# Kernel optimization log

Measured on AMD Instinct MI355X. Metric: run time of the kernel, lower is better.

The kernel has to match this reference:

```python
import jax, jax.numpy as jnp
from jax import lax
import numpy as np


D_MODEL = 1024
BATCH = 16
SEQ = 2048
DEPTH = 1

ATT_HEADS = 8
ATT_HEAD_DIM = 64
IDX_HEADS = 8
IDX_DIM = 64
TOPK_MAX = 256
Q_BLOCK = 128
ML_HEADS = 4
ML_HEAD_DIM = 128
ML_CHUNK = 64
CONV_WIDTH = 4
D_FF = 4 * D_MODEL
PLE_DIM = 256
ROPE_THETA = 10000.0
LN_EPS = 1e-5
DEEPNORM_ALPHA = (2.0 * DEPTH) ** 0.25
DEEPNORM_BETA = (8.0 * DEPTH) ** -0.25
IDX_W_SCALE = (IDX_HEADS ** -0.5) * (IDX_DIM ** -0.5)

ATT_W = ATT_HEADS * ATT_HEAD_DIM
IDX_QW = IDX_HEADS * IDX_DIM
ML_W = ML_HEADS * ML_HEAD_DIM
SPLIT_SPEC = (
    ('att_q', ATT_W), ('att_k', ATT_HEAD_DIM), ('att_v', ATT_HEAD_DIM),
    ('idx_q', IDX_QW), ('idx_k', IDX_DIM), ('idx_w', IDX_HEADS),
    ('ml_q', ML_W), ('ml_k', ML_W), ('ml_v', ML_W),
    ('ml_i', ML_HEADS), ('ml_f', ML_HEADS), ('ml_o', ML_W),
    ('gate_a', D_MODEL), ('gate_b', D_MODEL),
)
SPLIT_NAMES = tuple(n for n, _ in SPLIT_SPEC)
SPLIT_OFFSETS = tuple(int(o) for o in np.cumsum([w for _, w in SPLIT_SPEC])[:-1])
W_IN_COLS = sum(w for _, w in SPLIT_SPEC)


def layer_norm(x, g, b):
    xf = x.astype(jnp.float32)
    mu = jnp.mean(xf, axis=-1, keepdims=True)
    var = jnp.mean(jnp.square(xf - mu), axis=-1, keepdims=True)
    y = (xf - mu) * lax.rsqrt(var + LN_EPS) * g.astype(jnp.float32) + b.astype(jnp.float32)
    return y.astype(x.dtype)


def rope_tables(positions, dim):
    inv_freq = 1.0 / (ROPE_THETA ** (jnp.arange(0, dim, 2, dtype=jnp.float32) / dim))
    ang = positions.astype(jnp.float32)[..., None] * inv_freq
    return jnp.cos(ang), jnp.sin(ang)


def apply_rope(x, cos, sin):
    xf = x.astype(jnp.float32)
    x1, x2 = jnp.split(xf, 2, axis=-1)
    c = cos[:, :, None, :]
    s = sin[:, :, None, :]
    return jnp.concatenate([x1 * c - x2 * s, x2 * c + x1 * s], axis=-1).astype(x.dtype)


def dsa_attention(q, k, v, qi, ki, wi):
    B, S = q.shape[0], q.shape[1]
    k_sel = min(TOPK_MAX, S // 4)
    nb = S // Q_BLOCK
    kv = jnp.concatenate([k, v], axis=-1)
    ki32 = ki.astype(jnp.float32)
    key_pos = jnp.arange(S)

    def to_blocks(a):
        return jnp.moveaxis(a.reshape((B, nb, Q_BLOCK) + a.shape[2:]), 1, 0)

    def block(args):
        qb, qib, wb, t0 = args
        tq = t0 + jnp.arange(Q_BLOCK)
        causal = key_pos[None, :] <= tq[:, None]
        logits = jnp.einsum('bthd,bsd->bths', qib.astype(jnp.float32), ki32)
        score = jnp.einsum('bths,bth->bts', jax.nn.relu(logits), wb.astype(jnp.float32) * IDX_W_SCALE)
        score = jnp.where(causal[None], score, -jnp.inf)
        _, idx = lax.top_k(score, k_sel)
        kvg = jax.vmap(lambda a, i: a[i])(kv, idx)
        kg, vg = jnp.split(kvg, 2, axis=-1)
        valid = idx <= tq[None, :, None]
        s = jnp.einsum('bthd,btkd->bthk', qb, kg).astype(jnp.float32) * (ATT_HEAD_DIM ** -0.5)
        s = jnp.where(valid[:, :, None, :], s, -jnp.inf)
        pr = jax.nn.softmax(s, axis=-1)
        return jnp.einsum('bthk,btkd->bthd', pr.astype(vg.dtype), vg)

    out = lax.map(block, (to_blocks(q), to_blocks(qi), to_blocks(wi), jnp.arange(nb) * Q_BLOCK))
    return jnp.moveaxis(out, 0, 1).reshape(B, S, ATT_W)


def causal_dwconv(x, w, b):
    C = x.shape[-1]
    y = lax.conv_general_dilated(x, w[:, None, :], window_strides=(1,), padding=[(CONV_WIDTH - 1, 0)],
                                 dimension_numbers=('NWC', 'WIO', 'NWC'), feature_group_count=C)
    return y + b


def mlstm(q, k, v, i_pre, f_pre):
    B, S, H, d = q.shape
    L = ML_CHUNK
    nc = S // L

    def chunks4(a):
        return a.astype(jnp.float32).reshape(B, nc, L, H, d).transpose(1, 0, 3, 2, 4)

    def chunks3(a):
        return a.astype(jnp.float32).reshape(B, nc, L, H).transpose(1, 0, 3, 2)

    log_f = jax.nn.log_sigmoid(f_pre.astype(jnp.float32))
    tril = jnp.tril(jnp.ones((L, L), dtype=bool))

    def step(carry, xs):
        C, n, m = carry
        qc, kc, vc, ic, lfc = xs
        b = jnp.cumsum(lfc, axis=-1)
        dmat = b[..., :, None] - b[..., None, :] + ic[..., None, :]
        dmat = jnp.where(tril, dmat, -jnp.inf)
        inter = b + m[..., None]
        m_row = jnp.maximum(jnp.max(dmat, axis=-1), inter)
        w_intra = jnp.exp(dmat - m_row[..., None])
        w_inter = jnp.exp(inter - m_row)
        s = jnp.einsum('bhld,bhsd->bhls', qc, kc) * w_intra
        num = w_inter[..., None] * jnp.einsum('bhld,bhde->bhle', qc, C) + jnp.einsum('bhls,bhse->bhle', s, vc)
        den = w_inter * jnp.einsum('bhld,bhd->bhl', qc, n) + jnp.sum(s, axis=-1)
        h = num / jnp.maximum(jnp.abs(den), jnp.exp(-m_row))[..., None]
        b_last = b[..., -1]
        g = b_last[..., None] - b + ic
        m_new = jnp.maximum(b_last + m, jnp.max(g, axis=-1))
        w_k = jnp.exp(g - m_new[..., None])
        decay = jnp.exp(b_last + m - m_new)
        C = decay[..., None, None] * C + jnp.einsum('bhs,bhsd,bhse->bhde', w_k, kc, vc)
        n = decay[..., None] * n + jnp.einsum('bhs,bhsd->bhd', w_k, kc)
        return (C, n, m_new), h

    init = (jnp.zeros((B, H, d, d), jnp.float32), jnp.zeros((B, H, d), jnp.float32), jnp.zeros((B, H), jnp.float32))
    _, hs = lax.scan(step, init, (chunks4(q), chunks4(k), chunks4(v), chunks3(i_pre), chunks3(log_f)))
    return hs.transpose(1, 0, 3, 2, 4).reshape(B, S, H, d)


def head_norm(h, g):
    mu = jnp.mean(h, axis=-1, keepdims=True)
    var = jnp.mean(jnp.square(h - mu), axis=-1, keepdims=True)
    return (h - mu) * lax.rsqrt(var + LN_EPS) * g.astype(jnp.float32).reshape(ML_HEADS, ML_HEAD_DIM)


def setup_inputs(seed: int = 0) -> dict:
    key = jax.random.key(seed)
    ks = jax.random.split(key, 24)
    f32 = jnp.float32
    nrm = lambda k, shape, scale: jax.random.normal(k, shape, f32) * scale
    offsets = jax.random.randint(ks[2], (BATCH,), 0, 4096, dtype=jnp.int32)
    positions = offsets[:, None] + jnp.arange(SEQ, dtype=jnp.int32)[None, :]
    b_f = jnp.broadcast_to(jnp.linspace(3.0, 6.0, ML_HEADS, dtype=f32), (DEPTH, ML_HEADS))
    return {
        'x': nrm(ks[0], (BATCH, SEQ, D_MODEL), 1.0),
        'p': nrm(ks[1], (DEPTH, BATCH, SEQ, PLE_DIM), 1.0),
        'positions': positions,
        'w_in': nrm(ks[3], (DEPTH, D_MODEL, W_IN_COLS), D_MODEL ** -0.5),
        'conv_w': nrm(ks[4], (DEPTH, CONV_WIDTH, 2 * ML_W), CONV_WIDTH ** -0.5),
        'conv_b': nrm(ks[5], (DEPTH, 2 * ML_W), 0.01),
        'b_igate': nrm(ks[6], (DEPTH, ML_HEADS), 0.1),
        'b_fgate': b_f + nrm(ks[7], (DEPTH, ML_HEADS), 0.1),
        'ml_norm_g': 1.0 + nrm(ks[8], (DEPTH, ML_W), 0.02),
        'w_up_a': nrm(ks[9], (DEPTH, ATT_W, D_MODEL), ATT_W ** -0.5),
        'w_up_b': nrm(ks[10], (DEPTH, ML_W, D_MODEL), ML_W ** -0.5),
        'w_out': nrm(ks[11], (DEPTH, D_MODEL, D_MODEL), D_MODEL ** -0.5 * DEEPNORM_BETA),
        'ln1_g': 1.0 + nrm(ks[12], (DEPTH, D_MODEL), 0.02),
        'ln1_b': nrm(ks[13], (DEPTH, D_MODEL), 0.02),
        'w_ff1': nrm(ks[14], (DEPTH, D_MODEL, D_FF), D_MODEL ** -0.5),
        'w_ff2': nrm(ks[15], (DEPTH, D_FF, D_MODEL), D_FF ** -0.5 * DEEPNORM_BETA),
        'w_ple_gate': nrm(ks[16], (DEPTH, D_MODEL, D_MODEL), D_MODEL ** -0.5),
        'w_ple_proj': nrm(ks[17], (DEPTH, PLE_DIM, D_MODEL), PLE_DIM ** -0.5 * DEEPNORM_BETA),
        'ln2_g': 1.0 + nrm(ks[18], (DEPTH, D_MODEL), 0.02),
        'ln2_b': nrm(ks[19], (DEPTH, D_MODEL), 0.02),
    }


def reference(x, p, positions, w_in, conv_w, conv_b, b_igate, b_fgate, ml_norm_g, w_up_a, w_up_b, w_out,
              ln1_g, ln1_b, w_ff1, w_ff2, w_ple_gate, w_ple_proj, ln2_g, ln2_b):
    B, S, _ = x.shape
    cos_a, sin_a = rope_tables(positions, ATT_HEAD_DIM)
    cos_i, sin_i = rope_tables(positions, IDX_DIM)
    h = x
    for l in range(DEPTH):
        parts = dict(zip(SPLIT_NAMES, jnp.split(h @ w_in[l], SPLIT_OFFSETS, axis=-1)))
        q_a = apply_rope(parts['att_q'].reshape(B, S, ATT_HEADS, ATT_HEAD_DIM), cos_a, sin_a)
        k_a = apply_rope(parts['att_k'][:, :, None, :], cos_a, sin_a)[:, :, 0]
        q_i = apply_rope(parts['idx_q'].reshape(B, S, IDX_HEADS, IDX_DIM), cos_i, sin_i)
        k_i = apply_rope(parts['idx_k'][:, :, None, :], cos_i, sin_i)[:, :, 0]
        y_a = dsa_attention(q_a, k_a, parts['att_v'], q_i, k_i, parts['idx_w'])
        qk = jax.nn.silu(causal_dwconv(jnp.concatenate([parts['ml_q'], parts['ml_k']], axis=-1), conv_w[l], conv_b[l]))
        mq, mk = jnp.split(qk, 2, axis=-1)
        mq = mq.reshape(B, S, ML_HEADS, ML_HEAD_DIM)
        mk = mk.reshape(B, S, ML_HEADS, ML_HEAD_DIM) * (ML_HEAD_DIM ** -0.5)
        mv = parts['ml_v'].reshape(B, S, ML_HEADS, ML_HEAD_DIM)
        hm = mlstm(mq, mk, mv, parts['ml_i'] + b_igate[l], parts['ml_f'] + b_fgate[l])
        hm = head_norm(hm, ml_norm_g[l]).reshape(B, S, ML_W).astype(x.dtype)
        y_b = jax.nn.sigmoid(parts['ml_o']) * hm
        merged = jax.nn.sigmoid(parts['gate_a']) * (y_a @ w_up_a[l]) + jax.nn.sigmoid(parts['gate_b']) * (y_b @ w_up_b[l])
        h = layer_norm(DEEPNORM_ALPHA * h + merged @ w_out[l], ln1_g[l], ln1_b[l])
        ff = jnp.square(jax.nn.relu(h @ w_ff1[l])) @ w_ff2[l]
        r = DEEPNORM_ALPHA * h + ff
        r = r + jax.nn.sigmoid(r @ w_ple_gate[l]) * (p[l] @ w_ple_proj[l])
        h = layer_norm(r, ln2_g[l], ln2_b[l])
    return h
```

## Files before the change

kernel.hip:

```cpp
#include <hip/hip_runtime.h>
#include <hip/hip_cooperative_groups.h>
#include <cstdio>
#include <cstdint>
namespace cg = cooperative_groups;
#define MK_ONE 1
namespace pg8 {
#define PG8_LAS __attribute__((address_space(3)))
typedef unsigned short bf16_t;
typedef short bf16x8 __attribute__((ext_vector_type(8)));
typedef float f32x4 __attribute__((ext_vector_type(4)));
typedef unsigned u32x4 __attribute__((ext_vector_type(4)));
constexpr int BM = 256, BK = 64, HALF = 128, HTB = HALF * BK * 2  , STAGE_BYTES = 8 * HTB, NXCD = 8, WGM = 8;

__host__ __device__ __forceinline__ int lds_byte(int r, int c) { const int st = (r >> 4) * 2 + (c >> 5), rr = r & 15, cc = c & 31, ob = rr * 64 + cc * 2; return st * 1024 + (ob ^ (((ob >> 9) & 1) << 5)); }
__host__ __device__ __forceinline__ void stage_rc(int b, int& R, int& C) { const int st = b / 1024, sb = b % 1024, swz = sb ^ (((sb >> 9) & 1) << 5); R = (st >> 1) * 16 + swz / 64; C = (st & 1) * 32 + (swz % 64) / 2; }
__host__ __device__ __forceinline__ int perm32(int rho) { const int n = rho >> 4, i = rho & 15; return 8 * (i >> 2) + 4 * n + (i & 3); }

struct Unit { int pm, pn; };
struct Gemm { const bf16_t* A; const bf16_t* Bt; int M, N, K; };

struct StaticOrder {
    int nM, nN, nwg, G, c;
    __host__ __device__ void init(int M, int N, int G_, int c_) { nM = M / BM; nN = N / BM; nwg = nM * nN; G = G_; c = c_; }
    __host__ __device__ bool next(int i, Unit& u) const {
        const long L = (long)i * G + c; if (L >= nwg) return false;
        int wgid = (int)L; { const int q = nwg / NXCD, r = nwg % NXCD, xcd = wgid % NXCD, off = wgid / NXCD; wgid = (xcd < r ? xcd * (q + 1) : r * (q + 1) + (xcd - r) * q) + off; }
        const int nig = WGM * nN, gid = wgid / nig, fm = gid * WGM, gsz = (nM - fm) < WGM ? (nM - fm) : WGM;
        u.pm = fm + ((wgid % nig) % gsz); u.pn = (wgid % nig) / gsz; return true;
    }
    __device__ __forceinline__ void a_ready(const Unit&) const {}
    __device__ __forceinline__ void done(const Unit&) const {}
};

__device__ __forceinline__ unsigned cvt_pk_bf16(float lo, float hi) { unsigned r; asm volatile("v_cvt_pk_bf16_f32 %0, %1, %2" : "=v"(r) : "v"(lo), "v"(hi)); return r; }
template <class Epi, class Sched, bool ALIGN_EPI = false, bool SP2 = false>
__device__ __forceinline__ void gemm_phase(PG8_LAS unsigned char* lds, const Gemm g, const Sched& S, const Epi& E) {
    const int tid = threadIdx.x, wid = __builtin_amdgcn_readfirstlane(tid >> 6), lane = tid & 63, wr = wid >> 2, wc = wid & 3, fr = lane & 15, fq = lane >> 4;
    const int K = g.K, nt = K / BK;
    unsigned voffA[2], voffB[2];
#pragma unroll
    for (int i = 0; i < 2; ++i) { int R, C; stage_rc(tid * 16 + i * 8192, R, C); const int Rb = Epi::PERM ? ((R & ~31) + perm32(R & 31)) : R;
        voffA[i] = (unsigned)(R * K + C) * 2u; voffB[i] = (unsigned)(Rb * K + C) * 2u; }
    const size_t kstep = (size_t)(BK * 2);
    const size_t hstep = (size_t)HALF * K * 2;
    const size_t tstep = 2 * hstep;
    const unsigned ldsw = (unsigned)wid * 1024u;
    const int aoff = lds_byte(wr * 64 + fr, fq * 8), boff = lds_byte(wc * 32 + fr, fq * 8);
#define PG8_SA(b, h) (((b) * 2 + (h)) * HTB)
#define PG8_SB(b, h) ((4 + (b) * 2 + (h)) * HTB)
#define PG8_STAGE(bufoff, gbase, voff) do { _Pragma("unroll") for (int _i = 0; _i < 2; ++_i) \
        __builtin_amdgcn_global_load_lds((const unsigned*)((const char*)(gbase) + (voff)[_i]), (PG8_LAS unsigned*)(lds + (bufoff) + ldsw + _i * 8192), 16, 0, 0); } while (0)
#define PG8_LDA(dst, b, h) do { _Pragma("unroll") for (int m = 0; m < 4; ++m) _Pragma("unroll") for (int k = 0; k < 2; ++k) dst[m][k] = *(const PG8_LAS bf16x8*)(lds + PG8_SA(b, h) + aoff + m * 2048 + k * 1024); } while (0)
#define PG8_LDB(dst, b, h) do { _Pragma("unroll") for (int n = 0; n < 2; ++n) _Pragma("unroll") for (int k = 0; k < 2; ++k) dst[n][k] = *(const PG8_LAS bf16x8*)(lds + PG8_SB(b, h) + boff + n * 2048 + k * 1024); } while (0)
#define PG8_MMA(ai, bj, At, Bt) do { __builtin_amdgcn_s_setprio(1); _Pragma("unroll") for (int m = 0; m < 4; ++m) _Pragma("unroll") for (int n = 0; n < 2; ++n) _Pragma("unroll") for (int k = 0; k < 2; ++k) \
        acc[ai][bj][m][n] = __builtin_amdgcn_mfma_f32_16x16x32_bf16(Bt[n][k], At[m][k], acc[ai][bj][m][n], 0, 0, 0); __builtin_amdgcn_s_setprio(0); } while (0)
#define PG8_WAIT_V(n) asm volatile("s_waitcnt vmcnt(" #n ")" ::: "memory")
#define PG8_WAIT_L(n) asm volatile("s_waitcnt lgkmcnt(" #n ")" ::: "memory")
#define PG8_BAR __builtin_amdgcn_s_barrier()
#define PG8_SCHED __builtin_amdgcn_sched_barrier(0)
    Unit cur, nxt; int ui = 0;
    if (!S.next(0, cur)) return;
    f32x4 acc[2][2][4][2];
#pragma unroll
    for (int a = 0; a < 2; ++a)
#pragma unroll
        for (int b = 0; b < 2; ++b)
#pragma unroll
            for (int m = 0; m < 4; ++m)
#pragma unroll
                for (int n = 0; n < 2; ++n) acc[a][b][m][n] = (f32x4){0.f, 0.f, 0.f, 0.f};
    bf16x8 At[4][2], B0[2][2], B1[2][2];
    const char* cA = (const char*)g.A + (size_t)cur.pm * tstep; const char* cB = (const char*)g.Bt + (size_t)cur.pn * tstep;
    S.a_ready(cur);
    if constexpr (SP2) {
        PG8_STAGE(PG8_SB(0, 0), cB, voffB); PG8_STAGE(PG8_SB(0, 1), cB + hstep, voffB); PG8_STAGE(PG8_SA(0, 0), cA, voffA); PG8_STAGE(PG8_SA(0, 1), cA + hstep, voffA);
        if (wr == 1) PG8_BAR;
        PG8_WAIT_V(2); PG8_BAR;
        PG8_STAGE(PG8_SB(1, 0), cB + kstep, voffB); PG8_STAGE(PG8_SA(1, 0), cA + kstep, voffA); PG8_STAGE(PG8_SB(1, 1), cB + hstep + kstep, voffB);
        PG8_WAIT_V(6); PG8_BAR;
    } else {
        PG8_STAGE(PG8_SB(0, 0), cB, voffB); PG8_STAGE(PG8_SA(0, 0), cA, voffA); PG8_STAGE(PG8_SB(0, 1), cB + hstep, voffB); PG8_STAGE(PG8_SA(0, 1), cA + hstep, voffA);
        if (wr == 1) PG8_BAR;
        PG8_WAIT_V(4); PG8_BAR;
        PG8_STAGE(PG8_SB(1, 0), cB + kstep, voffB); PG8_STAGE(PG8_SA(1, 0), cA + kstep, voffA); PG8_STAGE(PG8_SB(1, 1), cB + hstep + kstep, voffB);
        PG8_WAIT_V(6); PG8_BAR;
    }
    for (;;) {
        const bool has_next = S.next(ui + 1, nxt);
        const char* nA = has_next ? (const char*)g.A + (size_t)nxt.pm * tstep : cA; const char* nB = has_next ? (const char*)g.Bt + (size_t)nxt.pn * tstep : cB;
        for (int t = 0; t < nt; t += 2) {
            const bool last = (t == nt - 2);
            const char* a1 = cA + (size_t)(t + 1) * kstep;
            const char* a2 = last ? nA : cA + (size_t)(t + 2) * kstep; const char* b2 = last ? nB : cB + (size_t)(t + 2) * kstep;
            const char* a3 = a2 + kstep; const char* b3 = b2 + kstep;
            if (last && has_next) S.a_ready(nxt);
            if constexpr (SP2) {
            PG8_LDB(B0, 0, 0); PG8_LDB(B1, 0, 1); PG8_SCHED; PG8_LDA(At, 0, 0); PG8_STAGE(PG8_SA(1, 1), a1 + hstep, voffA);
            PG8_WAIT_V(8); PG8_WAIT_L(0); PG8_BAR; PG8_MMA(0, 0, At, B0); PG8_MMA(0, 1, At, B1); PG8_BAR; PG8_SCHED;
            PG8_LDA(At, 0, 1); PG8_STAGE(PG8_SB(0, 0), b2, voffB); PG8_STAGE(PG8_SB(0, 1), b2 + hstep, voffB); PG8_STAGE(PG8_SA(0, 0), a2, voffA);
            PG8_WAIT_V(8); PG8_WAIT_L(0); PG8_BAR; PG8_MMA(1, 0, At, B0); PG8_MMA(1, 1, At, B1); PG8_BAR; PG8_SCHED;
            PG8_LDB(B0, 1, 0); PG8_LDB(B1, 1, 1); PG8_SCHED; PG8_LDA(At, 1, 0); PG8_STAGE(PG8_SA(0, 1), a2 + hstep, voffA);
            PG8_WAIT_V(8); PG8_WAIT_L(0); PG8_BAR; PG8_MMA(0, 0, At, B0); PG8_MMA(0, 1, At, B1); PG8_BAR; PG8_SCHED;
            PG8_LDA(At, 1, 1); PG8_STAGE(PG8_SB(1, 0), b3, voffB); PG8_STAGE(PG8_SB(1, 1), b3 + hstep, voffB); PG8_STAGE(PG8_SA(1, 0), a3, voffA);
            PG8_WAIT_V(8); PG8_WAIT_L(0); PG8_BAR; PG8_MMA(1, 0, At, B0); PG8_MMA(1, 1, At, B1); PG8_BAR; PG8_SCHED;
            } else {
            PG8_LDB(B0, 0, 0); PG8_SCHED; PG8_LDA(At, 0, 0); PG8_STAGE(PG8_SA(1, 1), a1 + hstep, voffA);
            PG8_WAIT_L(8); PG8_BAR; PG8_WAIT_L(0); PG8_MMA(0, 0, At, B0); PG8_BAR; PG8_SCHED;
            PG8_LDB(B1, 0, 1); PG8_STAGE(PG8_SB(0, 0), b2, voffB);
            PG8_BAR; PG8_WAIT_L(0); PG8_MMA(0, 1, At, B1); PG8_BAR;
            PG8_LDA(At, 0, 1); PG8_STAGE(PG8_SA(0, 0), a2, voffA);
            PG8_BAR; PG8_WAIT_L(0); PG8_MMA(1, 0, At, B0); PG8_BAR; PG8_SCHED;
            PG8_STAGE(PG8_SB(0, 1), b2 + hstep, voffB);
            PG8_WAIT_V(6); PG8_BAR; PG8_MMA(1, 1, At, B1); PG8_BAR;
            PG8_LDB(B0, 1, 0); PG8_SCHED; PG8_LDA(At, 1, 0); PG8_STAGE(PG8_SA(0, 1), a2 + hstep, voffA);
            PG8_WAIT_L(8); PG8_BAR; PG8_WAIT_L(0); PG8_MMA(0, 0, At, B0); PG8_BAR; PG8_SCHED;
            PG8_LDB(B1, 1, 1); PG8_STAGE(PG8_SB(1, 0), b3, voffB);
            PG8_BAR; PG8_WAIT_L(0); PG8_MMA(0, 1, At, B1); PG8_BAR;
            PG8_LDA(At, 1, 1); PG8_STAGE(PG8_SA(1, 0), a3, voffA);
            PG8_BAR; PG8_WAIT_L(0); PG8_MMA(1, 0, At, B0); PG8_BAR; PG8_SCHED;
            PG8_STAGE(PG8_SB(1, 1), b3 + hstep, voffB);
            PG8_WAIT_V(6); PG8_BAR; PG8_MMA(1, 1, At, B1); PG8_BAR;
            }
        }
        if constexpr (ALIGN_EPI) { if (wr == 0) PG8_BAR; }
        if constexpr (!Epi::AFTER_DRAIN) { E(acc, cur, wr, wc, fr, fq); S.done(cur); }
        if (!has_next) break;
#pragma unroll
        for (int a = 0; a < 2; ++a)
#pragma unroll
            for (int b = 0; b < 2; ++b)
#pragma unroll
                for (int m = 0; m < 4; ++m)
#pragma unroll
                    for (int n = 0; n < 2; ++n) acc[a][b][m][n] = (f32x4){0.f, 0.f, 0.f, 0.f};
        cur = nxt; cA = nA; cB = nB; ++ui;
        if constexpr (ALIGN_EPI) { if (wr == 1) PG8_BAR; }
    }
    PG8_WAIT_V(0);
    if constexpr (!ALIGN_EPI) { if (wr == 0) PG8_BAR; }
    PG8_BAR;
    if constexpr (Epi::AFTER_DRAIN) { E.fused(acc, cur, wr, wc, fr, fq, lds, wid, lane); S.done(cur); }
#undef PG8_SA
#undef PG8_SB
#undef PG8_STAGE
#undef PG8_LDA
#undef PG8_LDB
#undef PG8_MMA
#undef PG8_WAIT_V
#undef PG8_WAIT_L
#undef PG8_BAR
#undef PG8_SCHED
}
}

#ifndef MK_ONE
#define MK_ONE 1
#endif
#define GAS __attribute__((address_space(1)))
#define LAS __attribute__((address_space(3)))
typedef unsigned short bf16;
typedef short bf16x8 __attribute__((ext_vector_type(8)));
typedef float f32x4 __attribute__((ext_vector_type(4)));
typedef unsigned u32x4 __attribute__((ext_vector_type(4)));
typedef unsigned u32x2 __attribute__((ext_vector_type(2)));

constexpr int NWAVES = 8, NTHR = 512;
constexpr int M = 32768, SEQ = 2048, NB = 16, D = 1024, FF = 4096, PLE = 256;
constexpr int NWIN = 3328, WIN_LD = 5328;
constexpr float LN_EPS = 1e-5f;
constexpr float ALPHA = 1.189207115002721f;
constexpr float IDX_W_SCALE = 0.04419417382415922f;
constexpr float QA_SCALE = 0.125f * 1.4426950408889634f;
constexpr float MLK_SCALE = 0.08838834764831845f;
constexpr int LDS_BYTES = 147456;
constexpr int NPHASE = 12;

constexpr size_t MiB = 1u << 20;
constexpr size_t WS_WIN = 1 * MiB, WS_WGA = 8 * MiB, WS_WGB = 10 * MiB, WS_WUA = 12 * MiB, WS_WUB = 13 * MiB, WS_WOUT = 14 * MiB,
                 WS_WFF1 = 16 * MiB, WS_WFF2 = 24 * MiB, WS_WPG = 32 * MiB, WS_WPP = 34 * MiB;
constexpr size_t WS_COS = 35 * MiB, WS_SIN = 39 * MiB, WS_WI = 43 * MiB, WS_IG = 44 * MiB, WS_LF = 44 * MiB + 512 * 1024;
constexpr size_t WS_KA = 45 * MiB, WS_KI = 49 * MiB, WS_VAT = 53 * MiB;
constexpr size_t WS_BCUM = 57 * MiB, WS_CS = 58 * MiB, WS_MST = 59 * MiB, WS_DN = 60 * MiB, WS_NST = 61 * MiB, WS_CST = 208 * MiB;
constexpr size_t WS_XB = 64 * MiB, WS_PB = 128 * MiB, WS_QA = 144 * MiB, WS_QI = 176 * MiB, WS_MLQK = 208 * MiB, WS_MLV = 272 * MiB,
                 WS_MLO = 304 * MiB, WS_QC = 336 * MiB, WS_DC = 400 * MiB, WS_END = 464 * MiB;
constexpr size_t WS_TMP = 336 * MiB, WS_MRG = 400 * MiB, WS_H1 = 64 * MiB, WS_HF = 144 * MiB, WS_RB = 400 * MiB, WS_PROJ = 144 * MiB;

__device__ __forceinline__ unsigned f2bf(float f) { unsigned u = __builtin_bit_cast(unsigned, f); return (u + 0x7fffu + ((u >> 16) & 1u)) >> 16; }
typedef float f32x2_t __attribute__((ext_vector_type(2)));
typedef __bf16 bf16x2_t __attribute__((ext_vector_type(2)));
__device__ __forceinline__ unsigned pk2(float lo, float hi) { f32x2_t v = {lo, hi}; bf16x2_t b = __builtin_convertvector(v, bf16x2_t); return __builtin_bit_cast(unsigned, b); }
__device__ __forceinline__ float bflo(unsigned w) { return __builtin_bit_cast(float, w << 16); }
__device__ __forceinline__ float bfhi(unsigned w) { return __builtin_bit_cast(float, w & 0xffff0000u); }
__device__ __forceinline__ float sigmoidf_(float x) { return __builtin_amdgcn_rcpf(1.0f + __expf(-x)); }
#define LDS_WAIT() asm volatile("s_waitcnt lgkmcnt(0)" ::: "memory")

__constant__ double INVF[32] = {1.0, 0.7498942093324559, 0.5623413251903491, 0.4216965034285822, 0.31622776601683794, 0.23713737056616552, 0.1778279410038923, 0.1333521432163324,
    0.1, 0.07498942093324558, 0.05623413251903491, 0.042169650342858224, 0.03162277660168379, 0.023713737056616554, 0.01778279410038923, 0.01333521432163324,
    0.01, 0.007498942093324558, 0.005623413251903491, 0.004216965034285823, 0.0031622776601683794, 0.0023713737056616554, 0.0017782794100389228, 0.001333521432163324,
    0.001, 0.0007498942093324559, 0.0005623413251903491, 0.00042169650342858224, 0.00031622776601683794, 0.00023713737056616554, 0.00017782794100389227, 0.0001333521432163324};

struct Args {
    const float* in[20]; float* out; unsigned char* ws; int ph_lo, ph_hi;
};
enum { I_X = 0, I_P, I_POS, I_WIN, I_CONVW, I_CONVB, I_BIG, I_BFG, I_MLNG, I_WUA, I_WUB, I_WOUT, I_LN1G, I_LN1B, I_WFF1, I_WFF2, I_WPG, I_WPP, I_LN2G, I_LN2B };

__device__ __forceinline__ int win_src(int n) {
    if (n < 512) { const int hh = n >> 6, j = n & 63; return hh * 64 + (j >> 1) + 32 * (j & 1); }
    if (n < 1024) { const int mm = n - 512, hh = mm >> 6, j = mm & 63; return 640 + hh * 64 + (j >> 1) + 32 * (j & 1); }
    if (n < 1280) { const int mm = n - 1024;
        if (mm < 64) return 512 + (mm >> 1) + 32 * (mm & 1);
        if (mm < 128) { const int j = mm - 64; return 1152 + (j >> 1) + 32 * (j & 1); }
        if (mm < 192) return 576 + (mm - 128);
        if (mm < 200) return 1216 + (mm - 192);
        if (mm < 204) return 2760 + (mm - 200);
        if (mm < 208) return 2764 + (mm - 204);
        return -1; }
    if (n < 2304) return 1224 + (n - 1280);
    if (n < 2816) return 2248 + (n - 2304);
    return 2768 + (n - 2816);
}

template <class SrcF>
__device__ __forceinline__ void transpose_item(const float* W, int K, int ldw, bf16* WT, int Nrows, LAS float* scr, int item, int lane, SrcF src) {
    const int nblk = Nrows / 32, kb = item / nblk, nb = item % nblk, k0 = 64 * kb, n0 = 32 * nb;
    const int sc = src(n0 + (lane & 31));
#pragma unroll 8
    for (int i = 0; i < 32; ++i) { const int kk = 2 * i + (lane >> 5); scr[kk * 33 + (lane & 31)] = sc >= 0 ? W[(size_t)(k0 + kk) * ldw + sc] : 0.f; }
    LDS_WAIT(); asm volatile("" ::: "memory");
    const int c = lane & 7;
#pragma unroll
    for (int j = 0; j < 4; ++j) { const int n = (lane >> 3) + 8 * j; const LAS float* s = scr + (8 * c) * 33 + n;
        u32x4 o; o.x = pk2(s[0 * 33], s[1 * 33]); o.y = pk2(s[2 * 33], s[3 * 33]); o.z = pk2(s[4 * 33], s[5 * 33]); o.w = pk2(s[6 * 33], s[7 * 33]);
        *(u32x4*)(WT + (size_t)(n0 + n) * K + k0 + 8 * c) = o; }
    LDS_WAIT(); asm volatile("" ::: "memory");
}

struct EpiWin {
    static constexpr bool PERM = true, AFTER_DRAIN = false;
    bf16 *QA, *QI, *KA, *KI, *VAT, *MLQK, *MLV, *MLO; float *WI, *IG, *LF; const float *COS, *SIN, *b_ig, *b_fg;
    __device__ __forceinline__ void operator()(const f32x4 (&acc)[2][2][4][2], const pg8::Unit& u, int wr, int wc, int fr, int fq) const {
        const int pn = u.pn, row0 = u.pm * 256 + wr * 64 + fr;
#pragma unroll
        for (int ai = 0; ai < 2; ++ai)
#pragma unroll
            for (int m = 0; m < 4; ++m) { const int r = row0 + ai * 128 + m * 16;
#pragma unroll
                for (int bj = 0; bj < 2; ++bj) { const int cl = bj * 128 + wc * 32 + 8 * fq; f32x4 v0 = acc[ai][bj][m][0], v1 = acc[ai][bj][m][1];
                    const bool rope = (pn < 4) || (pn == 4 && cl < 128);
                    if (rope) {
                        const int i0 = (cl & 63) >> 1;
                        const f32x4 c = *(const f32x4*)(COS + (unsigned)r * 32 + i0), s = *(const f32x4*)(SIN + (unsigned)r * 32 + i0);
                        const float sc = (pn < 2) ? QA_SCALE : 1.0f;
                        f32x4 o0, o1;
                        o0[0] = (v0[0] * c[0] - v0[1] * s[0]) * sc; o0[1] = (v0[1] * c[0] + v0[0] * s[0]) * sc;
                        o0[2] = (v0[2] * c[1] - v0[3] * s[1]) * sc; o0[3] = (v0[3] * c[1] + v0[2] * s[1]) * sc;
                        o1[0] = (v1[0] * c[2] - v1[1] * s[2]) * sc; o1[1] = (v1[1] * c[2] + v1[0] * s[2]) * sc;
                        o1[2] = (v1[2] * c[3] - v1[3] * s[3]) * sc; o1[3] = (v1[3] * c[3] + v1[2] * s[3]) * sc;
                        bf16* dst;
                        if (pn < 2) dst = QA + (unsigned)r * 512 + pn * 256 + cl;
                        else if (pn < 4) dst = QI + (unsigned)r * 512 + (pn - 2) * 256 + cl;
                        else dst = (cl < 64) ? (KA + (unsigned)r * 64 + cl) : (KI + (unsigned)r * 64 + (cl - 64));
                        u32x4 w; w.x = pk2(o0[0], o0[1]); w.y = pk2(o0[2], o0[3]); w.z = pk2(o1[0], o1[1]); w.w = pk2(o1[2], o1[3]);
                        *(u32x4*)dst = w;
                    } else if (pn == 4) {
                        if (cl < 192) { const int d0 = cl - 128, b = r >> 11, t = r & 2047; bf16* base = VAT + ((unsigned)(b * 64 + d0)) * 2048 + t;
#pragma unroll
                            for (int j = 0; j < 4; ++j) { base[(unsigned)j * 2048] = (bf16)f2bf(v0[j]); base[(unsigned)(j + 4) * 2048] = (bf16)f2bf(v1[j]); } }
                        else if (cl == 192) { *(f32x4*)(WI + (unsigned)r * 8) = v0 * IDX_W_SCALE; *(f32x4*)(WI + (unsigned)r * 8 + 4) = v1 * IDX_W_SCALE; }
                        else if (cl == 200) { f32x4 ig, lf;
#pragma unroll
                            for (int j = 0; j < 4; ++j) { ig[j] = v0[j] + b_ig[j]; const float f = v1[j] + b_fg[j]; lf[j] = fminf(f, 0.f) - log1pf(__expf(-fabsf(f))); }
                            *(f32x4*)(IG + (unsigned)r * 4) = ig; *(f32x4*)(LF + (unsigned)r * 4) = lf; }
                    } else {
                        bf16* dst;
                        if (pn < 9) dst = MLQK + (unsigned)r * 1024 + (pn - 5) * 256 + cl;
                        else if (pn < 11) dst = MLV + (unsigned)r * 512 + (pn - 9) * 256 + cl;
                        else { dst = MLO + (unsigned)r * 512 + (pn - 11) * 256 + cl;
#pragma unroll
                            for (int j = 0; j < 4; ++j) { v0[j] = sigmoidf_(v0[j]); v1[j] = sigmoidf_(v1[j]); } }
                        u32x4 w; w.x = pk2(v0[0], v0[1]); w.y = pk2(v0[2], v0[3]); w.z = pk2(v1[0], v1[1]); w.w = pk2(v1[2], v1[3]);
                        *(u32x4*)dst = w;
                    }
                }
                asm volatile("" ::: "memory"); }
    }
};

template <int MODE> struct EpiB {
    static constexpr bool PERM = true, AFTER_DRAIN = false;
    bf16* O; float* OF; const bf16* IB; const float* IF; int ldc;
    __device__ __forceinline__ void operator()(const f32x4 (&acc)[2][2][4][2], const pg8::Unit& u, int wr, int wc, int fr, int fq) const {
        const int row0 = u.pm * 256 + wr * 64 + fr, col0 = u.pn * 256 + wc * 32 + 8 * fq;
#pragma unroll
        for (int ai = 0; ai < 2; ++ai)
#pragma unroll
            for (int m = 0; m < 4; ++m) { const unsigned ro = (unsigned)(row0 + ai * 128 + m * 16) * ldc + col0;
#pragma unroll
                for (int bj = 0; bj < 2; ++bj) { const unsigned off = ro + bj * 128; f32x4 v0 = acc[ai][bj][m][0], v1 = acc[ai][bj][m][1];
                    if (MODE == 0) {
#pragma unroll
                        for (int j = 0; j < 4; ++j) { v0[j] = sigmoidf_(v0[j]); v1[j] = sigmoidf_(v1[j]); }
                    } else if (MODE == 3) {
#pragma unroll
                        for (int j = 0; j < 4; ++j) { const float a = fmaxf(v0[j], 0.f), b = fmaxf(v1[j], 0.f); v0[j] = a * a; v1[j] = b * b; }
                    } else {
                        const u32x4 t = *(const u32x4*)(IB + off);
                        v0[0] *= bflo(t.x); v0[1] *= bfhi(t.x); v0[2] *= bflo(t.y); v0[3] *= bfhi(t.y);
                        v1[0] *= bflo(t.z); v1[1] *= bfhi(t.z); v1[2] *= bflo(t.w); v1[3] *= bfhi(t.w);
                        if (MODE == 2) { v0 += *(const f32x4*)(IF + off); v1 += *(const f32x4*)(IF + off + 4); }
                    }
                    if (MODE == 1) { *(f32x4*)(OF + off) = v0; *(f32x4*)(OF + off + 4) = v1; }
                    else { u32x4 w; w.x = pk2(v0[0], v0[1]); w.y = pk2(v0[2], v0[3]); w.z = pk2(v1[0], v1[1]); w.w = pk2(v1[2], v1[3]); *(u32x4*)(O + off) = w; }
                }
                if (MODE == 1 || MODE == 2) asm volatile("" ::: "memory"); }
    }
};
template <int MODE> struct EpiF {
    static constexpr bool PERM = false, AFTER_DRAIN = false;
    float* OF; bf16* O; const float* IF; const bf16* IB; int ldc;
    __device__ __forceinline__ void operator()(const f32x4 (&acc)[2][2][4][2], const pg8::Unit& u, int wr, int wc, int fr, int fq) const {
        const int row0 = u.pm * 256 + wr * 64 + fr, col0 = u.pn * 256 + wc * 32 + 4 * fq;
#pragma unroll
        for (int ai = 0; ai < 2; ++ai)
#pragma unroll
            for (int m = 0; m < 4; ++m) { const unsigned ro = (unsigned)(row0 + ai * 128 + m * 16) * ldc + col0;
#pragma unroll
                for (int bj = 0; bj < 2; ++bj)
#pragma unroll
                    for (int n = 0; n < 2; ++n) { const unsigned off = ro + bj * 128 + n * 16; f32x4 v = acc[ai][bj][m][n];
                        if (MODE == 0) { v += ALPHA * *(const f32x4*)(IF + off); *(f32x4*)(OF + off) = v; }
                        else if (MODE == 1) { const u32x2 t = *(const u32x2*)(IB + off);
                            v[0] += ALPHA * bflo(t.x); v[1] += ALPHA * bfhi(t.x); v[2] += ALPHA * bflo(t.y); v[3] += ALPHA * bfhi(t.y);
                            *(f32x4*)(OF + off) = v; u32x2 w; w.x = pk2(v[0], v[1]); w.y = pk2(v[2], v[3]); *(u32x2*)(O + off) = w; }
                        else if (MODE == 2) { *(f32x4*)(OF + off) = v; }
                        else { const f32x4 pr = *(const f32x4*)(IF + off); f32x4 r = *(const f32x4*)(OF + off);
#pragma unroll
                            for (int j = 0; j < 4; ++j) r[j] += sigmoidf_(v[j]) * pr[j];
                            *(f32x4*)(OF + off) = r; }
                    }
                if (MODE != 2) asm volatile("" ::: "memory"); }
    }
};

__device__ __forceinline__ float wave_sum(float v) {
#pragma unroll
    for (int o = 1; o < 64; o <<= 1) v += __shfl_xor(v, o);
    return v;
}
__device__ __forceinline__ float wave_max(float v) {
#pragma unroll
    for (int o = 1; o < 64; o <<= 1) v = fmaxf(v, __shfl_xor(v, o));
    return v;
}
#define MFMA16(a, b, c) __builtin_amdgcn_mfma_f32_16x16x32_bf16((a), (b), (c), 0, 0, 0)

template <bool TO_BF16>
__device__ __forceinline__ void ln_row(const float* xrow, const float* gam, const float* bet, float* of, bf16* ob, int lane) {
    const f32x4* xr = (const f32x4*)xrow + lane;
    f32x4 v[4]; float s = 0.f;
#pragma unroll
    for (int j = 0; j < 4; ++j) { v[j] = xr[64 * j]; s += (v[j][0] + v[j][1]) + (v[j][2] + v[j][3]); }
    const float mean = wave_sum(s) * (1.f / 1024.f); float s2 = 0.f;
#pragma unroll
    for (int j = 0; j < 4; ++j) { v[j] = v[j] - mean; s2 += (v[j][0] * v[j][0] + v[j][1] * v[j][1]) + (v[j][2] * v[j][2] + v[j][3] * v[j][3]); }
    const float rstd = 1.f / sqrtf(wave_sum(s2) * (1.f / 1024.f) + LN_EPS);
#pragma unroll
    for (int j = 0; j < 4; ++j) { const f32x4 g = ((const f32x4*)gam)[lane + 64 * j], b = ((const f32x4*)bet)[lane + 64 * j]; const f32x4 o = v[j] * rstd * g + b;
        if (TO_BF16) { u32x2 w; w.x = pk2(o[0], o[1]); w.y = pk2(o[2], o[3]); ((u32x2*)ob)[lane + 64 * j] = w; }
        else ((f32x4*)of)[lane + 64 * j] = o; }
}

constexpr int SC_LD = 2052;
constexpr int MK_OFF = 16 * SC_LD * 4;
__device__ __forceinline__ void mixa_unit(const bf16* QI, const bf16* KI, const float* WI, bf16* QA  , const bf16* KA, const bf16* VAT,
                                          LAS unsigned char* lds, int b, int qt) {
    const int tid = threadIdx.x, w = __builtin_amdgcn_readfirstlane(tid >> 6), lane = tid & 63, n = lane & 15, g = lane >> 4;
    const int rowbase = b * SEQ + qt * 16, nk16 = qt + 1;
    LAS float* SC = (LAS float*)lds;
    LAS unsigned long long* MK = (LAS unsigned long long*)(lds + MK_OFF);
    const f32x4 zero4 = {0.f, 0.f, 0.f, 0.f};
    {
        bf16x8 qf[8][2];
        const bf16* qrow = QI + (size_t)(rowbase + n) * 512 + 8 * g;
#pragma unroll
        for (int h = 0; h < 8; ++h) { qf[h][0] = *(const bf16x8*)(qrow + h * 64); qf[h][1] = *(const bf16x8*)(qrow + h * 64 + 32); }
        const f32x4 w0 = *(const f32x4*)(WI + (size_t)(rowbase + n) * 8), w1 = *(const f32x4*)(WI + (size_t)(rowbase + n) * 8 + 4);
        const float wv[8] = {w0[0], w0[1], w0[2], w0[3], w1[0], w1[1], w1[2], w1[3]};
        const bf16* kbase = KI + (size_t)(b * SEQ + n) * 64 + 8 * g;
        bf16x8 nk0 = *(const bf16x8*)(kbase + (size_t)w * 1024), nk1 = *(const bf16x8*)(kbase + (size_t)w * 1024 + 32);
        for (int kt = w; kt < nk16; kt += 8) {
            const bf16x8 k0 = nk0, k1 = nk1;
            { const int ktn = (kt + 8 < nk16) ? kt + 8 : kt; nk0 = *(const bf16x8*)(kbase + (size_t)ktn * 1024); nk1 = *(const bf16x8*)(kbase + (size_t)ktn * 1024 + 32); }
            f32x4 sc = zero4;
#pragma unroll
            for (int h = 0; h < 8; ++h) { f32x4 a = MFMA16(k0, qf[h][0], zero4); a = MFMA16(k1, qf[h][1], a);
#pragma unroll
                for (int i = 0; i < 4; ++i) sc[i] += fmaxf(a[i], 0.f) * wv[h]; }
            if (kt == qt) {
#pragma unroll
                for (int i = 0; i < 4; ++i) if (4 * g + i > n) sc[i] = -INFINITY; }
            *(LAS f32x4*)(SC + n * SC_LD + kt * 16 + 4 * g) = sc;
        }
    }
    __syncthreads();
#pragma unroll 1
    for (int qq = 0; qq < 2; ++qq) {
        const int nq = 2 * w + qq, t = qt * 16 + nq, Lr = 16 * nk16, nj = (Lr + 63) >> 6;
        unsigned key[32];
#pragma unroll
        for (int j = 0; j < 32; ++j) { const int idx = lane + 64 * j; float v = -INFINITY; if (j < nj && idx < Lr) v = SC[nq * SC_LD + idx];
            const unsigned uu = __builtin_bit_cast(unsigned, v); key[j] = (uu & 0x80000000u) ? ~uu : (uu | 0x80000000u); }
        if (t + 1 <= 256) {
#pragma unroll
            for (int j = 0; j < 32; ++j) { const unsigned long long mm = __ballot(lane + 64 * j <= t); if (lane == 0) MK[nq * 32 + j] = mm; }
        } else {
            unsigned T = 0u; bool exact = false;
#pragma unroll 1
            for (int bit = 31; bit >= 0; --bit) {
                const unsigned cand = T | (1u << bit); int cnt = 0;
#pragma unroll
                for (int j = 0; j < 32; ++j) if (j < nj) cnt += __popcll(__ballot(key[j] >= cand));
                if (cnt >= 256) { T = cand; if (cnt == 256) { exact = true; break; } }
            }
            int need = 0x7fffffff;
            if (!exact) { int cgt = 0;
#pragma unroll
                for (int j = 0; j < 32; ++j) if (j < nj) cgt += __popcll(__ballot(key[j] > T));
                need = 256 - cgt; }
            int tb = 0; const unsigned long long ltm = (1ull << lane) - 1ull;
#pragma unroll
            for (int j = 0; j < 32; ++j) {
                unsigned long long selm = 0ull;
                if (j < nj) { const bool eq = key[j] == T; const unsigned long long eqm = __ballot(eq);
                    const int myrank = tb + __popcll(eqm & ltm);
                    selm = __ballot(key[j] > T || (eq && myrank < need)); tb += __popcll(eqm); }
                if (lane == 0) MK[nq * 32 + j] = selm;
            }
        }
    }
    __syncthreads();
    {
        constexpr int TLD = 72;
        LAS bf16* KT = (LAS bf16*)lds;
        LAS bf16* VTT = (LAS bf16*)(lds + 2 * 64 * TLD * 2);
        const bf16* qrow = QA + (size_t)(rowbase + n) * 512 + w * 64 + 8 * g;
        const bf16x8 qa0 = *(const bf16x8*)qrow, qa1 = *(const bf16x8*)(qrow + 32);
        f32x4 o[4] = {zero4, zero4, zero4, zero4}; float mrun = -1e30f, lsum = 0.f;
        const int nT = (nk16 + 3) >> 2;
        const int srow = tid >> 3, sch = tid & 7;
        const bf16* kg = KA + (size_t)(b * SEQ + srow) * 64 + sch * 8;
        const bf16* vg = VAT + (size_t)(b * 64 + srow) * 2048 + sch * 8;
        u32x4 rk = *(const u32x4*)kg, rv = *(const u32x4*)vg;
        *(LAS u32x4*)(KT + srow * TLD + sch * 8) = rk; *(LAS u32x4*)(VTT + srow * TLD + sch * 8) = rv;
        __syncthreads();
        for (int T = 0; T < nT; ++T) {
            const int buf = T & 1;
            if (T + 1 < nT) { rk = *(const u32x4*)(kg + (size_t)(T + 1) * 4096); rv = *(const u32x4*)(vg + (T + 1) * 64); }
            const LAS bf16* kt = KT + buf * 64 * TLD; const LAS bf16* vt = VTT + buf * 64 * TLD;
            const unsigned long long mw = MK[n * 32 + T];
#pragma unroll
            for (int kb2 = 0; kb2 < 2; ++kb2) {
                f32x4 st[2];
#pragma unroll
                for (int tt = 0; tt < 2; ++tt) { const LAS bf16* kp = kt + (32 * kb2 + 16 * tt + n) * TLD + 8 * g;
                    const bf16x8 k0 = *(const LAS bf16x8*)kp, k1 = *(const LAS bf16x8*)(kp + 32);
                    st[tt] = MFMA16(k0, qa0, zero4); st[tt] = MFMA16(k1, qa1, st[tt]); }
                const unsigned hs = (kb2 ? (unsigned)(mw >> 32) : (unsigned)mw) >> (4 * g);
                float bm = -INFINITY;
#pragma unroll
                for (int tt = 0; tt < 2; ++tt)
#pragma unroll
                    for (int i = 0; i < 4; ++i) { const bool sel = (hs >> (16 * tt + i)) & 1u; st[tt][i] = sel ? st[tt][i] : -INFINITY; bm = fmaxf(bm, st[tt][i]); }
                bm = fmaxf(bm, __shfl_xor(bm, 16)); bm = fmaxf(bm, __shfl_xor(bm, 32));
                const float mn = fmaxf(mrun, bm), alpha = __builtin_amdgcn_exp2f(mrun - mn); mrun = mn;
                float ps = 0.f;
#pragma unroll
                for (int tt = 0; tt < 2; ++tt)
#pragma unroll
                    for (int i = 0; i < 4; ++i) { st[tt][i] = __builtin_amdgcn_exp2f(st[tt][i] - mn); ps += st[tt][i]; }
                lsum = lsum * alpha + ps;
                u32x4 pw; pw.x = pk2(st[0][0], st[0][1]); pw.y = pk2(st[0][2], st[0][3]); pw.z = pk2(st[1][0], st[1][1]); pw.w = pk2(st[1][2], st[1][3]);
                const bf16x8 pb = __builtin_bit_cast(bf16x8, pw);
#pragma unroll
                for (int dt = 0; dt < 4; ++dt) { const LAS bf16* vp = vt + (16 * dt + n) * TLD + 32 * kb2 + 4 * g;
                    const u32x2 lo = *(const LAS u32x2*)vp, hi = *(const LAS u32x2*)(vp + 16);
                    u32x4 vv; vv.x = lo.x; vv.y = lo.y; vv.z = hi.x; vv.w = hi.y;
                    o[dt] = o[dt] * alpha; o[dt] = MFMA16(__builtin_bit_cast(bf16x8, vv), pb, o[dt]); }
            }
            if (T + 1 < nT) { *(LAS u32x4*)(KT + (buf ^ 1) * 64 * TLD + srow * TLD + sch * 8) = rk; *(LAS u32x4*)(VTT + (buf ^ 1) * 64 * TLD + srow * TLD + sch * 8) = rv; }
            __syncthreads();
        }
        lsum += __shfl_xor(lsum, 16); lsum += __shfl_xor(lsum, 32);
        const float inv = 1.0f / lsum;
        bf16* orow = QA + (size_t)(rowbase + n) * 512 + w * 64 + 4 * g;
#pragma unroll
        for (int dt = 0; dt < 4; ++dt) { u32x2 ww; ww.x = pk2(o[dt][0] * inv, o[dt][1] * inv); ww.y = pk2(o[dt][2] * inv, o[dt][3] * inv); *(u32x2*)(orow + dt * 16) = ww; }
    }
    __syncthreads();
}

constexpr int KW_LD = 72;
__device__ __forceinline__ void m1_unit(const bf16* MLQK, const bf16* MLV, const float* IG, const float* LF, const float* conv_w, const float* conv_b,
                                        bf16* QC, bf16* DC, float* DN, float* BCUM, float* CS, LAS unsigned char* lds, int unit) {
    const int c = unit & 31, bh = unit >> 5, h = bh & 3, b = bh >> 2;
    const int tid = threadIdx.x, w = __builtin_amdgcn_readfirstlane(tid >> 6), lane = tid & 63, n = lane & 15, g = lane >> 4;
    const int rowbase = b * SEQ + c * 64;
    LAS float* WK = (LAS float*)lds;
    LAS bf16* KWT = (LAS bf16*)(lds + 1024);
    LAS bf16* VT = (LAS bf16*)(lds + 1024 + 128 * KW_LD * 2);
    if (w == 0) {
        const float lf = LF[(size_t)(rowbase + lane) * 4 + h], ig = IG[(size_t)(rowbase + lane) * 4 + h];
        float bc = lf;
#pragma unroll
        for (int o = 1; o < 64; o <<= 1) { const float tt = __shfl_up(bc, o); if (lane >= o) bc += tt; }
        const float bl = __shfl(bc, 63), gj = bl - bc + ig, mg = wave_max(gj);
        WK[lane] = __expf(gj - mg);
        BCUM[(size_t)(rowbase + lane) * 4 + h] = bc;
        if (lane == 0) { CS[unit * 2] = bl; CS[unit * 2 + 1] = mg; }
    }
    __syncthreads();
    {
        const int isk = (tid >> 4) & 1, cgi = tid & 15, rl = tid >> 5;
        const int ch = isk * 512 + h * 128 + cgi * 8;
        float cw[4][8], cb[8];
#pragma unroll
        for (int j = 0; j < 4; ++j) { const f32x4 a = *(const f32x4*)(conv_w + j * 1024 + ch), bb = *(const f32x4*)(conv_w + j * 1024 + ch + 4);
            cw[j][0] = a[0]; cw[j][1] = a[1]; cw[j][2] = a[2]; cw[j][3] = a[3]; cw[j][4] = bb[0]; cw[j][5] = bb[1]; cw[j][6] = bb[2]; cw[j][7] = bb[3]; }
        { const f32x4 a = *(const f32x4*)(conv_b + ch), bb = *(const f32x4*)(conv_b + ch + 4);
            cb[0] = a[0]; cb[1] = a[1]; cb[2] = a[2]; cb[3] = a[3]; cb[4] = bb[0]; cb[5] = bb[1]; cb[6] = bb[2]; cb[7] = bb[3]; }
        float x[7][8];
#pragma unroll
        for (int rr = 0; rr < 7; ++rr) { const int tl = c * 64 + 4 * rl + rr - 3;
            u32x4 t = {0u, 0u, 0u, 0u};
            if (tl >= 0) t = *(const u32x4*)(MLQK + (size_t)(b * SEQ + tl) * 1024 + ch);
            x[rr][0] = bflo(t.x); x[rr][1] = bfhi(t.x); x[rr][2] = bflo(t.y); x[rr][3] = bfhi(t.y); x[rr][4] = bflo(t.z); x[rr][5] = bfhi(t.z); x[rr][6] = bflo(t.w); x[rr][7] = bfhi(t.w); }
#pragma unroll
        for (int oo = 0; oo < 4; ++oo) { const int jr = 4 * rl + oo; float y[8];
#pragma unroll
            for (int e = 0; e < 8; ++e) { float a = cb[e];
#pragma unroll
                for (int j = 0; j < 4; ++j) a += cw[j][e] * x[oo + j][e];
                a = a * sigmoidf_(a); y[e] = isk ? a * MLK_SCALE : a; }
            u32x4 wv; wv.x = pk2(y[0], y[1]); wv.y = pk2(y[2], y[3]); wv.z = pk2(y[4], y[5]); wv.w = pk2(y[6], y[7]);
            *(u32x4*)(QC + (size_t)(rowbase + jr) * 1024 + ch) = wv;
            if (isk) { const float wk = WK[jr];
#pragma unroll
                for (int e = 0; e < 8; ++e) KWT[(cgi * 8 + e) * KW_LD + jr] = (bf16)f2bf(y[e] * wk); }
        }
#pragma unroll
        for (int q = 0; q < 2; ++q) { const int idx = tid + 512 * q, row = idx >> 4, cgv = idx & 15;
            const u32x4 t = *(const u32x4*)(MLV + (size_t)(rowbase + row) * 512 + h * 128 + cgv * 8);
            LAS bf16* vp = VT + (cgv * 8) * KW_LD + row;
            vp[0 * KW_LD] = (bf16)(t.x & 0xffffu); vp[1 * KW_LD] = (bf16)(t.x >> 16); vp[2 * KW_LD] = (bf16)(t.y & 0xffffu); vp[3 * KW_LD] = (bf16)(t.y >> 16);
            vp[4 * KW_LD] = (bf16)(t.z & 0xffffu); vp[5 * KW_LD] = (bf16)(t.z >> 16); vp[6 * KW_LD] = (bf16)(t.w & 0xffffu); vp[7 * KW_LD] = (bf16)(t.w >> 16); }
    }
    __syncthreads();
    {
        f32x4 acc[8];
#pragma unroll
        for (int et = 0; et < 8; ++et) acc[et] = (f32x4){0.f, 0.f, 0.f, 0.f};
#pragma unroll
        for (int ks = 0; ks < 2; ++ks) { const bf16x8 a = *(const LAS bf16x8*)(KWT + (16 * w + n) * KW_LD + 32 * ks + 8 * g);
#pragma unroll
            for (int et = 0; et < 8; ++et) { const bf16x8 bfr = *(const LAS bf16x8*)(VT + (16 * et + n) * KW_LD + 32 * ks + 8 * g); acc[et] = MFMA16(a, bfr, acc[et]); } }
        bf16* dcu = DC + (size_t)unit * 16384;
#pragma unroll
        for (int et = 0; et < 8; ++et) { u32x2 ww; ww.x = pk2(acc[et][0], acc[et][1]); ww.y = pk2(acc[et][2], acc[et][3]); *(u32x2*)(dcu + (16 * et + n) * 128 + 16 * w + 4 * g) = ww; }
        if (tid < 128) { float s = 0.f;
#pragma unroll 8
            for (int j = 0; j < 64; ++j) s += __builtin_bit_cast(float, (unsigned)KWT[tid * KW_LD + j] << 16);
            DN[(size_t)unit * 128 + tid] = s; }
    }
    __syncthreads();
}

constexpr int CT_LD = 136;
__device__ __forceinline__ void m3_unit(const bf16* QC, bf16* MLV  , const bf16* MLO, const float* IG, const float* BCUM, const float* MST,
                                        const bf16* DC, const float* DN, const float* gnorm, LAS unsigned char* lds, int unit) {
    const int c = unit & 31, bh = unit >> 5, h = bh & 3, b = bh >> 2;
    const int tid = threadIdx.x, w = __builtin_amdgcn_readfirstlane(tid >> 6), lane = tid & 63, n = lane & 15, g = lane >> 4;
    const int rowbase = b * SEQ + c * 64;
    LAS float* U = (LAS float*)lds; LAS float* R = U + 64; LAS float* WINT = U + 128; LAS float* EMR = U + 192; LAS float* NS = U + 256; LAS float* XCH = U + 384;
    LAS bf16* CT = (LAS bf16*)(lds + 4096);
    LAS bf16* KS = (LAS bf16*)(lds + 4096 + 128 * CT_LD * 2);
    LAS bf16* VT = (LAS bf16*)(lds + 4096 + 128 * CT_LD * 2 + 64 * CT_LD * 2);
    if (w == 0) {
        const float bc = BCUM[(size_t)(rowbase + lane) * 4 + h], ig = IG[(size_t)(rowbase + lane) * 4 + h], mc = MST[unit];
        const float uu = ig - bc; float a = uu;
#pragma unroll
        for (int o = 1; o < 64; o <<= 1) { const float tt = __shfl_up(a, o); if (lane >= o) a = fmaxf(a, tt); }
        const float mrow = bc + fmaxf(a, mc);
        U[lane] = uu; R[lane] = bc - mrow; WINT[lane] = __expf(bc + mc - mrow); EMR[lane] = __expf(-mrow);
    }
    {
        const bf16* dcu = DC + (size_t)unit * 16384;
#pragma unroll
        for (int q = 0; q < 4; ++q) { const int idx = tid + 512 * q, e = idx >> 4, dg = idx & 15; *(LAS u32x4*)(CT + e * CT_LD + dg * 8) = *(const u32x4*)(dcu + idx * 8); }
#pragma unroll
        for (int q = 0; q < 2; ++q) { const int idx = tid + 512 * q, s = idx >> 4, dg = idx & 15;
            *(LAS u32x4*)(KS + s * CT_LD + dg * 8) = *(const u32x4*)(QC + (size_t)(rowbase + s) * 1024 + 512 + h * 128 + dg * 8); }
#pragma unroll
        for (int q = 0; q < 2; ++q) { const int idx = tid + 512 * q, row = idx >> 4, cgv = idx & 15;
            const u32x4 t = *(const u32x4*)(MLV + (size_t)(rowbase + row) * 512 + h * 128 + cgv * 8);
            LAS bf16* vp = VT + (cgv * 8) * KW_LD + row;
            vp[0 * KW_LD] = (bf16)(t.x & 0xffffu); vp[1 * KW_LD] = (bf16)(t.x >> 16); vp[2 * KW_LD] = (bf16)(t.y & 0xffffu); vp[3 * KW_LD] = (bf16)(t.y >> 16);
            vp[4 * KW_LD] = (bf16)(t.z & 0xffffu); vp[5 * KW_LD] = (bf16)(t.z >> 16); vp[6 * KW_LD] = (bf16)(t.w & 0xffffu); vp[7 * KW_LD] = (bf16)(t.w >> 16); }
        if (tid < 128) NS[tid] = DN[(size_t)unit * 128 + tid];
    }
    __syncthreads();
#ifdef M3_LITE
    {
        const int lt = w & 3, eh = w >> 2, l = 16 * lt + n;
#pragma unroll
        for (int j = 0; j < 4; ++j) { const int e0 = 16 * (4 * eh + j) + 4 * g; float y[4];
#pragma unroll
            for (int i = 0; i < 4; ++i) { const int e = e0 + i;
                y[i] = 0.f;
                if (M3_LITE & 1) y[i] += __builtin_bit_cast(float, (unsigned)CT[e * CT_LD + ((l * 2 + 1) & 127)] << 16);
                if (M3_LITE & 2) y[i] += __builtin_bit_cast(float, (unsigned)KS[l * CT_LD + e] << 16);
                if (M3_LITE & 4) y[i] += __builtin_bit_cast(float, (unsigned)VT[e * KW_LD + l] << 16);
                if (M3_LITE & 8) y[i] += NS[e];
                if (M3_LITE & 16) y[i] += U[l] + R[l];
                if (M3_LITE & 32) y[i] += WINT[l] + EMR[l]; }
            const size_t off = (size_t)(rowbase + l) * 512 + h * 128 + e0;
            u32x2 ww; ww.x = pk2(y[0], y[1]); ww.y = pk2(y[2], y[3]); *(u32x2*)(MLV + off) = ww; }
        __syncthreads();
        return;
    }
#endif
    const int lt = w & 3, eh = w >> 2, l = 16 * lt + n;
    bf16x8 qf[4];
    { const bf16* qrow = QC + (size_t)(rowbase + l) * 1024 + h * 128 + 8 * g;
#pragma unroll
        for (int ks = 0; ks < 4; ++ks) qf[ks] = *(const bf16x8*)(qrow + 32 * ks); }
    const f32x4 zero4 = {0.f, 0.f, 0.f, 0.f};
    f32x4 sw[4]; const float Rl = R[l], wint = WINT[l], emr = EMR[l];
    float dsum = 0.f;
#pragma unroll
    for (int st = 0; st < 4; ++st) {
        sw[st] = zero4;
        if (st <= lt) { f32x4 acc = zero4;
#pragma unroll
            for (int ks = 0; ks < 4; ++ks) { const bf16x8 a = *(const LAS bf16x8*)(KS + (16 * st + n) * CT_LD + 32 * ks + 8 * g); acc = MFMA16(a, qf[ks], acc); }
#pragma unroll
            for (int i = 0; i < 4; ++i) { const int s = 16 * st + 4 * g + i; const float wgt = (s <= l) ? __expf(U[s] + Rl) : 0.f; sw[st][i] = acc[i] * wgt; dsum += sw[st][i]; } }
    }
    dsum += __shfl_xor(dsum, 16); dsum += __shfl_xor(dsum, 32);
    float qn = 0.f;
#pragma unroll
    for (int ks = 0; ks < 4; ++ks) { const u32x4 qq = __builtin_bit_cast(u32x4, qf[ks]); const LAS float* np = NS + 32 * ks + 8 * g;
        qn += bflo(qq.x) * np[0] + bfhi(qq.x) * np[1] + bflo(qq.y) * np[2] + bfhi(qq.y) * np[3] + bflo(qq.z) * np[4] + bfhi(qq.z) * np[5] + bflo(qq.w) * np[6] + bfhi(qq.w) * np[7]; }
    qn += __shfl_xor(qn, 16); qn += __shfl_xor(qn, 32);
    const float den = wint * qn + dsum;
    const float rden = 1.0f / fmaxf(fabsf(den), emr);
    f32x4 hv[4]; float s1 = 0.f;
#pragma unroll
    for (int j = 0; j < 4; ++j) { const int et = 4 * eh + j;
        f32x4 accS = zero4, accC = zero4;
#pragma unroll
        for (int kb = 0; kb < 2; ++kb) if (2 * kb <= lt) {
            u32x4 pw; pw.x = pk2(sw[2 * kb][0], sw[2 * kb][1]); pw.y = pk2(sw[2 * kb][2], sw[2 * kb][3]); pw.z = pk2(sw[2 * kb + 1][0], sw[2 * kb + 1][1]); pw.w = pk2(sw[2 * kb + 1][2], sw[2 * kb + 1][3]);
            const LAS bf16* vp = VT + (16 * et + n) * KW_LD + 32 * kb + 4 * g;
            const u32x2 lo = *(const LAS u32x2*)vp, hi = *(const LAS u32x2*)(vp + 16);
            u32x4 vv; vv.x = lo.x; vv.y = lo.y; vv.z = hi.x; vv.w = hi.y;
            accS = MFMA16(__builtin_bit_cast(bf16x8, vv), __builtin_bit_cast(bf16x8, pw), accS); }
#pragma unroll
        for (int ks = 0; ks < 4; ++ks) { const bf16x8 a = *(const LAS bf16x8*)(CT + (16 * et + n) * CT_LD + 32 * ks + 8 * g); accC = MFMA16(a, qf[ks], accC); }
#pragma unroll
        for (int i = 0; i < 4; ++i) { hv[j][i] = (wint * accC[i] + accS[i]) * rden; s1 += hv[j][i]; }
    }
    s1 += __shfl_xor(s1, 16); s1 += __shfl_xor(s1, 32);
    const float mloc = s1 * (1.f / 64.f); float q2 = 0.f;
#pragma unroll
    for (int j = 0; j < 4; ++j)
#pragma unroll
        for (int i = 0; i < 4; ++i) { const float dd = hv[j][i] - mloc; q2 += dd * dd; }
    q2 += __shfl_xor(q2, 16); q2 += __shfl_xor(q2, 32);
    if (g == 0) { XCH[(l * 2 + eh) * 2] = mloc; XCH[(l * 2 + eh) * 2 + 1] = q2; }
    __syncthreads();
    {
        const float mo = XCH[(l * 2 + (eh ^ 1)) * 2], qo = XCH[(l * 2 + (eh ^ 1)) * 2 + 1];
        const float mean = 0.5f * (mloc + mo), dm = mloc - mo, m2 = q2 + qo + 32.f * dm * dm;
        const float rstd = 1.0f / sqrtf(m2 * (1.f / 128.f) + LN_EPS);
#pragma unroll
        for (int j = 0; j < 4; ++j) { const int e0 = 16 * (4 * eh + j) + 4 * g;
            const f32x4 gn = *(const f32x4*)(gnorm + h * 128 + e0);
            const size_t off = (size_t)(rowbase + l) * 512 + h * 128 + e0;
            const u32x2 so = *(const u32x2*)(MLO + off);
            const float y0 = (hv[j][0] - mean) * rstd * gn[0] * bflo(so.x), y1 = (hv[j][1] - mean) * rstd * gn[1] * bfhi(so.x);
            const float y2 = (hv[j][2] - mean) * rstd * gn[2] * bflo(so.y), y3 = (hv[j][3] - mean) * rstd * gn[3] * bfhi(so.y);
            u32x2 ww; ww.x = pk2(y0, y1); ww.y = pk2(y2, y3); *(u32x2*)(MLV + off) = ww; }
    }
    __syncthreads();
}

__global__ void __launch_bounds__(NTHR, 2) fwd_kernel(Args args) {
    extern __shared__ __attribute__((aligned(16))) unsigned char lds_raw[];
    LAS unsigned char* lds = (LAS unsigned char*)lds_raw;
    cg::grid_group grid = cg::this_grid();
    const int tid = threadIdx.x, lane = tid & 63, wave = __builtin_amdgcn_readfirstlane(tid >> 6);
    const int G = gridDim.x, bx = blockIdx.x;
    const int gw = bx * NWAVES + wave, NGW = G * NWAVES;
    const int gt = bx * NTHR + tid, NGT = G * NTHR;
    unsigned char* ws = args.ws;
    const int lo = args.ph_lo, hi = args.ph_hi;
#ifndef PH_MASK
#define PH_MASK 0xfff
#endif
#define IN(k) (((PH_MASK >> (k)) & 1) && lo <= (k) && (k) < hi)
#define SEAM(k) do { if (IN(k) && IN((k) + 1)) { asm volatile("s_waitcnt vmcnt(0) lgkmcnt(0)" ::: "memory"); grid.sync(); \
    if (tid == 0) { __builtin_amdgcn_fence(__ATOMIC_ACQUIRE, "agent"); asm volatile("s_waitcnt vmcnt(0)" ::: "memory"); } __syncthreads(); } } while (0)
    float* OUT = args.out;
#define PHASE_PTRS() unsigned char* wsb = ws; asm volatile("" : "+s"(wsb)); \
    bf16* WinT = (bf16*)(wsb + WS_WIN); bf16* WgaT = (bf16*)(wsb + WS_WGA); bf16* WgbT = (bf16*)(wsb + WS_WGB); bf16* WuaT = (bf16*)(wsb + WS_WUA); bf16* WubT = (bf16*)(wsb + WS_WUB); \
    bf16* WoutT = (bf16*)(wsb + WS_WOUT); bf16* Wff1T = (bf16*)(wsb + WS_WFF1); bf16* Wff2T = (bf16*)(wsb + WS_WFF2); bf16* WpgT = (bf16*)(wsb + WS_WPG); bf16* WppT = (bf16*)(wsb + WS_WPP); \
    float* COS = (float*)(wsb + WS_COS); float* SIN = (float*)(wsb + WS_SIN); float* WI = (float*)(wsb + WS_WI); float* IG = (float*)(wsb + WS_IG); float* LF = (float*)(wsb + WS_LF); \
    bf16* KA = (bf16*)(wsb + WS_KA); bf16* KI = (bf16*)(wsb + WS_KI); bf16* VAT = (bf16*)(wsb + WS_VAT); \
    float* BCUM = (float*)(wsb + WS_BCUM); float* CS = (float*)(wsb + WS_CS); float* MST = (float*)(wsb + WS_MST); float* DN = (float*)(wsb + WS_DN); \
    bf16* XB = (bf16*)(wsb + WS_XB); bf16* PB = (bf16*)(wsb + WS_PB); bf16* QA = (bf16*)(wsb + WS_QA); bf16* QI = (bf16*)(wsb + WS_QI); bf16* MLQK = (bf16*)(wsb + WS_MLQK); \
    bf16* MLV = (bf16*)(wsb + WS_MLV); bf16* MLO = (bf16*)(wsb + WS_MLO); bf16* QC = (bf16*)(wsb + WS_QC); bf16* DC = (bf16*)(wsb + WS_DC); \
    bf16* TMP = (bf16*)(wsb + WS_TMP); bf16* MRG = (bf16*)(wsb + WS_MRG); bf16* H1 = (bf16*)(wsb + WS_H1); bf16* HF = (bf16*)(wsb + WS_HF); bf16* RB = (bf16*)(wsb + WS_RB); \
    float* PROJ = (float*)(wsb + WS_PROJ); bf16* CST = (bf16*)(wsb + WS_CST); float* NST = (float*)(wsb + WS_NST); (void)CST; (void)NST; \
    (void)WinT; (void)WgaT; (void)WgbT; (void)WuaT; (void)WubT; (void)WoutT; (void)Wff1T; (void)Wff2T; (void)WpgT; (void)WppT; (void)COS; (void)SIN; (void)WI; (void)IG; (void)LF; (void)KA; (void)KI; (void)VAT; \
    (void)BCUM; (void)CS; (void)MST; (void)DN; (void)XB; (void)PB; (void)QA; (void)QI; (void)MLQK; (void)MLV; (void)MLO; (void)QC; (void)DC; (void)TMP; (void)MRG; (void)H1; (void)HF; (void)RB; (void)PROJ
#define LAUNDER_I(v) asm volatile("" : "+s"(v))

    if (IN(0)) { PHASE_PTRS();
        LAS float* scr = (LAS float*)(lds + wave * 16384);
        const float* w_in = args.in[I_WIN]; const float* x = args.in[I_X];
        constexpr int I_A = 16 * (NWIN / 32), I_G = 16 * 32, I_U = 8 * 32, I_O = 16 * 32, I_1 = 16 * 128, I_2 = 64 * 32, I_PG = 16 * 32, I_PP = 4 * 32;
        constexpr int NITEMS = I_A + 2 * I_G + 2 * I_U + I_O + I_1 + I_2 + I_PG + I_PP;
        for (int it = gw; it < NITEMS; it += NGW) {
            int r = it;
            if (r < I_A) { transpose_item(w_in, 1024, WIN_LD, WinT, NWIN, scr, r, lane, [](int n) { return win_src(n); }); continue; } r -= I_A;
            if (r < I_G) { transpose_item(w_in, 1024, WIN_LD, WgaT, 1024, scr, r, lane, [](int n) { return 3280 + n; }); continue; } r -= I_G;
            if (r < I_G) { transpose_item(w_in, 1024, WIN_LD, WgbT, 1024, scr, r, lane, [](int n) { return 4304 + n; }); continue; } r -= I_G;
            if (r < I_U) { transpose_item(args.in[I_WUA], 512, 1024, WuaT, 1024, scr, r, lane, [](int n) { return n; }); continue; } r -= I_U;
            if (r < I_U) { transpose_item(args.in[I_WUB], 512, 1024, WubT, 1024, scr, r, lane, [](int n) { return n; }); continue; } r -= I_U;
            if (r < I_O) { transpose_item(args.in[I_WOUT], 1024, 1024, WoutT, 1024, scr, r, lane, [](int n) { return n; }); continue; } r -= I_O;
            if (r < I_1) { transpose_item(args.in[I_WFF1], 1024, 4096, Wff1T, 4096, scr, r, lane, [](int n) { return n; }); continue; } r -= I_1;
            if (r < I_2) { transpose_item(args.in[I_WFF2], 4096, 1024, Wff2T, 1024, scr, r, lane, [](int n) { return n; }); continue; } r -= I_2;
            if (r < I_PG) { transpose_item(args.in[I_WPG], 1024, 1024, WpgT, 1024, scr, r, lane, [](int n) { return n; }); continue; } r -= I_PG;
            transpose_item(args.in[I_WPP], 256, 1024, WppT, 1024, scr, r, lane, [](int n) { return n; });
        }
        for (int i = gt; i < M * D / 8; i += NGT) { const f32x4 a = ((const f32x4*)x)[2 * i], b = ((const f32x4*)x)[2 * i + 1];
            u32x4 o; o.x = pk2(a[0], a[1]); o.y = pk2(a[2], a[3]); o.z = pk2(b[0], b[1]); o.w = pk2(b[2], b[3]); ((u32x4*)XB)[i] = o; }
        { const float* p = args.in[I_P];
            for (int i = gt; i < M * PLE / 8; i += NGT) { const f32x4 a = ((const f32x4*)p)[2 * i], b = ((const f32x4*)p)[2 * i + 1];
                u32x4 o; o.x = pk2(a[0], a[1]); o.y = pk2(a[2], a[3]); o.z = pk2(b[0], b[1]); o.w = pk2(b[2], b[3]); ((u32x4*)PB)[i] = o; } }
        { const int* pos = (const int*)args.in[I_POS];
            for (int i = gt; i < M * 32; i += NGT) { const int m = i >> 5, f = i & 31; const double a = (double)pos[m] * INVF[f] * 0.15915494309189535;
                const float rev = (float)(a - floor(a)); COS[i] = __builtin_amdgcn_cosf(rev); SIN[i] = __builtin_amdgcn_sinf(rev); } }
    }
    SEAM(0);
    if (IN(1)) { PHASE_PTRS();
        int Kv = D; LAUNDER_I(Kv); pg8::Gemm gm{XB, WinT, M, NWIN, Kv}; pg8::StaticOrder S; S.init(M, NWIN, G, bx);
        EpiWin E{QA, QI, KA, KI, VAT, MLQK, MLV, MLO, WI, IG, LF, COS, SIN, args.in[I_BIG], args.in[I_BFG]};
        pg8::gemm_phase<EpiWin, pg8::StaticOrder, true, true>(lds, gm, S, E);
    }
    SEAM(1);
    if (IN(2)) { PHASE_PTRS();
#ifdef NO_MIXA
        for (int i = gt; i < M * 512 / 8; i += NGT) ((u32x4*)QA)[i] = (u32x4){0u, 0u, 0u, 0u};
#else
        for (int pr = bx; pr < NB * 64; pr += G) { const int b = pr >> 6, j = pr & 63;
            mixa_unit(QI, KI, WI, QA, KA, VAT, lds, b, 127 - j);
            mixa_unit(QI, KI, WI, QA, KA, VAT, lds, b, j); }
#endif
        for (int u = bx; u < 2048; u += G) m1_unit(MLQK, MLV, IG, LF, args.in[I_CONVW], args.in[I_CONVB], QC, DC, DN, BCUM, CS, lds, u);
    }
    SEAM(2);
    if (IN(3)) { PHASE_PTRS();
        for (int item = gt; item < 64 * 2048; item += NGT) { const int bh = item >> 11, rem = item & 2047;
            float st[8] = {0.f, 0.f, 0.f, 0.f, 0.f, 0.f, 0.f, 0.f}; float m = 0.f;
#pragma unroll 4
            for (int c = 0; c < 32; ++c) { const float bl = CS[(bh * 32 + c) * 2], mg = CS[(bh * 32 + c) * 2 + 1];
                const float mn = fmaxf(bl + m, mg), a = __expf(bl + m - mn), s = __expf(mg - mn); m = mn;
                const u32x4 d = *(const u32x4*)(DC + (size_t)(bh * 32 + c) * 16384 + rem * 8);
                u32x4 o; o.x = pk2(st[0], st[1]); o.y = pk2(st[2], st[3]); o.z = pk2(st[4], st[5]); o.w = pk2(st[6], st[7]); *(u32x4*)(CST + (size_t)(bh * 32 + c) * 16384 + rem * 8) = o;
                st[0] = a * st[0] + s * bflo(d.x); st[1] = a * st[1] + s * bfhi(d.x); st[2] = a * st[2] + s * bflo(d.y); st[3] = a * st[3] + s * bfhi(d.y);
                st[4] = a * st[4] + s * bflo(d.z); st[5] = a * st[5] + s * bfhi(d.z); st[6] = a * st[6] + s * bflo(d.w); st[7] = a * st[7] + s * bfhi(d.w); } }
        for (int item = gt; item < 64 * 128; item += NGT) { const int bh = item >> 7, dd = item & 127; float st = 0.f, m = 0.f;
            for (int c = 0; c < 32; ++c) { const float bl = CS[(bh * 32 + c) * 2], mg = CS[(bh * 32 + c) * 2 + 1];
                if (dd == 0) MST[bh * 32 + c] = m;
                const float mn = fmaxf(bl + m, mg), a = __expf(bl + m - mn), s = __expf(mg - mn); m = mn;
                const float d = DN[(size_t)(bh * 32 + c) * 128 + dd]; NST[(size_t)(bh * 32 + c) * 128 + dd] = st; st = a * st + s * d; } }
    }
    SEAM(3);
    if (IN(4)) { PHASE_PTRS();
        for (int u = bx; u < 2048; u += G) m3_unit(QC, MLV, MLO, IG, BCUM, MST, CST, NST, args.in[I_MLNG], lds, u);
    }
    SEAM(4);
    if (IN(5)) { PHASE_PTRS();
        pg8::StaticOrder S; S.init(M, D, G, bx);
        { int Kv = D; LAUNDER_I(Kv); pg8::Gemm gm{XB, WgaT, M, D, Kv}; EpiB<0> E{TMP, nullptr, nullptr, nullptr, D}; pg8::gemm_phase<EpiB<0>, pg8::StaticOrder, true, true>(lds, gm, S, E); }
        { int Kv = 512; LAUNDER_I(Kv); pg8::Gemm gm{QA, WuaT, M, D, Kv}; EpiB<1> E{nullptr, OUT, TMP, nullptr, D}; pg8::gemm_phase<EpiB<1>, pg8::StaticOrder, true, true>(lds, gm, S, E); }
        { int Kv = D; LAUNDER_I(Kv); pg8::Gemm gm{XB, WgbT, M, D, Kv}; EpiB<0> E{TMP, nullptr, nullptr, nullptr, D}; pg8::gemm_phase<EpiB<0>, pg8::StaticOrder, true, true>(lds, gm, S, E); }
        { int Kv = 512; LAUNDER_I(Kv); pg8::Gemm gm{MLV, WubT, M, D, Kv}; EpiB<2> E{MRG, nullptr, TMP, OUT, D}; pg8::gemm_phase<EpiB<2>, pg8::StaticOrder, true, true>(lds, gm, S, E); }
    }
    SEAM(5);
    if (IN(6)) { PHASE_PTRS();
        pg8::StaticOrder S; S.init(M, D, G, bx);
        int Kv = D; LAUNDER_I(Kv); pg8::Gemm gm{MRG, WoutT, M, D, Kv}; EpiF<0> E{OUT, nullptr, args.in[I_X], nullptr, D}; pg8::gemm_phase<EpiF<0>, pg8::StaticOrder, true, true>(lds, gm, S, E);
    }
    SEAM(6);
    if (IN(7)) { PHASE_PTRS(); for (int m = gw; m < M; m += NGW) ln_row<true>(OUT + (size_t)m * D, args.in[I_LN1G], args.in[I_LN1B], nullptr, H1 + (size_t)m * D, lane); }
    SEAM(7);
    if (IN(8)) { PHASE_PTRS();
        pg8::StaticOrder S; S.init(M, FF, G, bx);
        int Kv = D; LAUNDER_I(Kv); pg8::Gemm gm{H1, Wff1T, M, FF, Kv}; EpiB<3> E{HF, nullptr, nullptr, nullptr, FF}; pg8::gemm_phase<EpiB<3>, pg8::StaticOrder, true, true>(lds, gm, S, E);
    }
    SEAM(8);
    if (IN(9)) { PHASE_PTRS();
        pg8::StaticOrder S; S.init(M, D, G, bx);
        int Kv = FF; LAUNDER_I(Kv); pg8::Gemm gm{HF, Wff2T, M, D, Kv}; EpiF<1> E{OUT, RB, nullptr, H1, D}; pg8::gemm_phase<EpiF<1>, pg8::StaticOrder, true, true>(lds, gm, S, E);
    }
    SEAM(9);
    if (IN(10)) { PHASE_PTRS();
        pg8::StaticOrder S; S.init(M, D, G, bx);
#if !defined(P10_ONLY) || P10_ONLY == 1
        { int Kv = PLE; LAUNDER_I(Kv); pg8::Gemm gm{PB, WppT, M, D, Kv}; EpiF<2> E{PROJ, nullptr, nullptr, nullptr, D}; pg8::gemm_phase<EpiF<2>, pg8::StaticOrder, true, true>(lds, gm, S, E); }
#endif
#if !defined(P10_ONLY) || P10_ONLY == 2
        { int Kv = D; LAUNDER_I(Kv); pg8::Gemm gm{RB, WpgT, M, D, Kv}; EpiF<3> E{OUT, nullptr, PROJ, nullptr, D}; pg8::gemm_phase<EpiF<3>, pg8::StaticOrder, true, true>(lds, gm, S, E); }
#endif
    }
    SEAM(10);
    if (IN(11)) { PHASE_PTRS(); for (int m = gw; m < M; m += NGW) ln_row<false>(OUT + (size_t)m * D, args.in[I_LN2G], args.in[I_LN2B], OUT + (size_t)m * D, nullptr, lane); }
#undef IN
#undef SEAM
}

extern "C" void kernel_launch(void* const* d_in, const int* in_sizes, int n_in, void* d_out, int out_size, void* d_ws, size_t ws_size, hipStream_t stream) {
    static int grid = 0;
    if (grid == 0) {
        if (n_in != 20 || out_size != M * D || ws_size < WS_END) { fprintf(stderr, "kernel_launch: unexpected problem shape (n_in %d, out %d, ws %zu)\n", n_in, out_size, ws_size); grid = -1; return; }
        int dev = 0, cus = 0, per_cu = 0;
        hipGetDevice(&dev); hipDeviceGetAttribute(&cus, hipDeviceAttributeMultiprocessorCount, dev);
        if (hipFuncSetAttribute((const void*)fwd_kernel, hipFuncAttributeMaxDynamicSharedMemorySize, LDS_BYTES) != hipSuccess) { fprintf(stderr, "kernel_launch: hipFuncSetAttribute failed\n"); grid = -1; return; }
        if (hipOccupancyMaxActiveBlocksPerMultiprocessor(&per_cu, (const void*)fwd_kernel, NTHR, LDS_BYTES) != hipSuccess || per_cu < 1) { fprintf(stderr, "kernel_launch: occupancy query says %d\n", per_cu); per_cu = 1; }
        (void)hipGetLastError();
        grid = cus * (per_cu > 1 ? 1 : per_cu);
        if (grid <= 0) { grid = -1; return; }
    }
    if (grid < 0) return;
    Args a{};
    for (int i = 0; i < 20; ++i) a.in[i] = (const float*)d_in[i];
    a.out = (float*)d_out; a.ws = (unsigned char*)d_ws;
#if MK_ONE
    a.ph_lo = 0; a.ph_hi = NPHASE;
    void* params[] = {&a};
    hipError_t e = hipLaunchCooperativeKernel((const void*)fwd_kernel, dim3(grid), dim3(NTHR), params, LDS_BYTES, stream);
    if (e != hipSuccess) fprintf(stderr, "cooperative launch failed: %s (grid %d)\n", hipGetErrorString(e), grid);
#else
    for (int ph = 0; ph < NPHASE; ++ph) { a.ph_lo = ph; a.ph_hi = ph + 1; hipLaunchKernelGGL(fwd_kernel, dim3(grid), dim3(NTHR), LDS_BYTES, stream, a); }
#endif
}
```

Measured before the change: 2.437 ms.

## Add XCD-hierarchical grid barrier, separate attention output buffer, and pipelined inner loops

```diff
diff --git a/kernel.hip b/kernel.hip
--- a/kernel.hip
+++ b/kernel.hip
@@ -182,7 +182,7 @@
 constexpr size_t WS_KA = 45 * MiB, WS_KI = 49 * MiB, WS_VAT = 53 * MiB;
 constexpr size_t WS_BCUM = 57 * MiB, WS_CS = 58 * MiB, WS_MST = 59 * MiB, WS_DN = 60 * MiB, WS_NST = 61 * MiB, WS_CST = 208 * MiB;
 constexpr size_t WS_XB = 64 * MiB, WS_PB = 128 * MiB, WS_QA = 144 * MiB, WS_QI = 176 * MiB, WS_MLQK = 208 * MiB, WS_MLV = 272 * MiB,
-                 WS_MLO = 304 * MiB, WS_QC = 336 * MiB, WS_DC = 400 * MiB, WS_END = 464 * MiB;
+                 WS_MLO = 304 * MiB, WS_QC = 336 * MiB, WS_DC = 400 * MiB, WS_YA = 464 * MiB, WS_END = 496 * MiB;
 constexpr size_t WS_TMP = 336 * MiB, WS_MRG = 400 * MiB, WS_H1 = 64 * MiB, WS_HF = 144 * MiB, WS_RB = 400 * MiB, WS_PROJ = 144 * MiB;
 
 __device__ __forceinline__ unsigned f2bf(float f) { unsigned u = __builtin_bit_cast(unsigned, f); return (u + 0x7fffu + ((u >> 16) & 1u)) >> 16; }
@@ -355,24 +355,31 @@
 #define MFMA16(a, b, c) __builtin_amdgcn_mfma_f32_16x16x32_bf16((a), (b), (c), 0, 0, 0)
 
 template <bool TO_BF16>
-__device__ __forceinline__ void ln_row(const float* xrow, const float* gam, const float* bet, float* of, bf16* ob, int lane) {
-    const f32x4* xr = (const f32x4*)xrow + lane;
-    f32x4 v[4]; float s = 0.f;
-#pragma unroll
-    for (int j = 0; j < 4; ++j) { v[j] = xr[64 * j]; s += (v[j][0] + v[j][1]) + (v[j][2] + v[j][3]); }
-    const float mean = wave_sum(s) * (1.f / 1024.f); float s2 = 0.f;
-#pragma unroll
-    for (int j = 0; j < 4; ++j) { v[j] = v[j] - mean; s2 += (v[j][0] * v[j][0] + v[j][1] * v[j][1]) + (v[j][2] * v[j][2] + v[j][3] * v[j][3]); }
-    const float rstd = 1.f / sqrtf(wave_sum(s2) * (1.f / 1024.f) + LN_EPS);
-#pragma unroll
-    for (int j = 0; j < 4; ++j) { const f32x4 g = ((const f32x4*)gam)[lane + 64 * j], b = ((const f32x4*)bet)[lane + 64 * j]; const f32x4 o = v[j] * rstd * g + b;
-        if (TO_BF16) { u32x2 w; w.x = pk2(o[0], o[1]); w.y = pk2(o[2], o[3]); ((u32x2*)ob)[lane + 64 * j] = w; }
-        else ((f32x4*)of)[lane + 64 * j] = o; }
+__device__ __forceinline__ void ln_row2(const float* x0, const float* x1, const float* gam, const float* bet, float* of0, float* of1, bf16* ob0, bf16* ob1, int lane) {
+    const f32x4* xr0 = (const f32x4*)x0 + lane; const f32x4* xr1 = (const f32x4*)x1 + lane;
+    f32x4 v[4], u[4]; float s = 0.f, t = 0.f;
+#pragma unroll
+    for (int j = 0; j < 4; ++j) { v[j] = xr0[64 * j]; u[j] = xr1[64 * j]; }
+#pragma unroll
+    for (int j = 0; j < 4; ++j) { s += (v[j][0] + v[j][1]) + (v[j][2] + v[j][3]); t += (u[j][0] + u[j][1]) + (u[j][2] + u[j][3]); }
+#pragma unroll
+    for (int o = 1; o < 64; o <<= 1) { s += __shfl_xor(s, o); t += __shfl_xor(t, o); }
+    const float mean0 = s * (1.f / 1024.f), mean1 = t * (1.f / 1024.f); float s2 = 0.f, t2 = 0.f;
+#pragma unroll
+    for (int j = 0; j < 4; ++j) { v[j] = v[j] - mean0; u[j] = u[j] - mean1;
+        s2 += (v[j][0] * v[j][0] + v[j][1] * v[j][1]) + (v[j][2] * v[j][2] + v[j][3] * v[j][3]); t2 += (u[j][0] * u[j][0] + u[j][1] * u[j][1]) + (u[j][2] * u[j][2] + u[j][3] * u[j][3]); }
+#pragma unroll
+    for (int o = 1; o < 64; o <<= 1) { s2 += __shfl_xor(s2, o); t2 += __shfl_xor(t2, o); }
+    const float r0 = 1.f / sqrtf(s2 * (1.f / 1024.f) + LN_EPS), r1 = 1.f / sqrtf(t2 * (1.f / 1024.f) + LN_EPS);
+#pragma unroll
+    for (int j = 0; j < 4; ++j) { const f32x4 g = ((const f32x4*)gam)[lane + 64 * j], b = ((const f32x4*)bet)[lane + 64 * j]; const f32x4 o0 = v[j] * r0 * g + b, o1 = u[j] * r1 * g + b;
+        if (TO_BF16) { u32x2 w; w.x = pk2(o0[0], o0[1]); w.y = pk2(o0[2], o0[3]); ((u32x2*)ob0)[lane + 64 * j] = w; w.x = pk2(o1[0], o1[1]); w.y = pk2(o1[2], o1[3]); ((u32x2*)ob1)[lane + 64 * j] = w; }
+        else { ((f32x4*)of0)[lane + 64 * j] = o0; ((f32x4*)of1)[lane + 64 * j] = o1; } }
 }
 
 constexpr int SC_LD = 2052;
 constexpr int MK_OFF = 16 * SC_LD * 4;
-__device__ __forceinline__ void mixa_unit(const bf16* QI, const bf16* KI, const float* WI, bf16* QA  , const bf16* KA, const bf16* VAT,
+__device__ __forceinline__ void mixa_unit(const bf16* QI, const bf16* KI, const float* WI, const bf16* QA, bf16* YA, const bf16* KA, const bf16* VAT,
                                           LAS unsigned char* lds, int b, int qt) {
     const int tid = threadIdx.x, w = __builtin_amdgcn_readfirstlane(tid >> 6), lane = tid & 63, n = lane & 15, g = lane >> 4;
     const int rowbase = b * SEQ + qt * 16, nk16 = qt + 1;
@@ -387,20 +394,28 @@
         const f32x4 w0 = *(const f32x4*)(WI + (size_t)(rowbase + n) * 8), w1 = *(const f32x4*)(WI + (size_t)(rowbase + n) * 8 + 4);
         const float wv[8] = {w0[0], w0[1], w0[2], w0[3], w1[0], w1[1], w1[2], w1[3]};
         const bf16* kbase = KI + (size_t)(b * SEQ + n) * 64 + 8 * g;
-        bf16x8 nk0 = *(const bf16x8*)(kbase + (size_t)w * 1024), nk1 = *(const bf16x8*)(kbase + (size_t)w * 1024 + 32);
-        for (int kt = w; kt < nk16; kt += 8) {
-            const bf16x8 k0 = nk0, k1 = nk1;
-            { const int ktn = (kt + 8 < nk16) ? kt + 8 : kt; nk0 = *(const bf16x8*)(kbase + (size_t)ktn * 1024); nk1 = *(const bf16x8*)(kbase + (size_t)ktn * 1024 + 32); }
-            f32x4 sc = zero4;
-#pragma unroll
-            for (int h = 0; h < 8; ++h) { f32x4 a = MFMA16(k0, qf[h][0], zero4); a = MFMA16(k1, qf[h][1], a);
-#pragma unroll
-                for (int i = 0; i < 4; ++i) sc[i] += fmaxf(a[i], 0.f) * wv[h]; }
-            if (kt == qt) {
-#pragma unroll
-                for (int i = 0; i < 4; ++i) if (4 * g + i > n) sc[i] = -INFINITY; }
-            *(LAS f32x4*)(SC + n * SC_LD + kt * 16 + 4 * g) = sc;
+        const int ntw = (nk16 > w) ? ((nk16 - w + 7) >> 3) : 0;
+        bf16x8 ka[2][2], kbv[2][2];
+#define P1_LOAD(dst, g0) do { _Pragma("unroll") for (int i_ = 0; i_ < 2; ++i_) { int ti_ = (g0) * 2 + i_; ti_ = ti_ < ntw ? ti_ : (ntw - 1); const bf16* p_ = kbase + (size_t)(w + 8 * ti_) * 1024; \
+            dst[i_][0] = *(const bf16x8*)p_; dst[i_][1] = *(const bf16x8*)(p_ + 32); } } while (0)
+#define P1_COMP(src, g0) do { _Pragma("unroll") for (int i_ = 0; i_ < 2; ++i_) { const int ti_ = (g0) * 2 + i_; if (ti_ < ntw) { const int kt = w + 8 * ti_; f32x4 sc = zero4; \
+            _Pragma("unroll") for (int h = 0; h < 8; ++h) { f32x4 a = MFMA16(src[i_][0], qf[h][0], zero4); a = MFMA16(src[i_][1], qf[h][1], a); \
+                _Pragma("unroll") for (int i = 0; i < 4; ++i) sc[i] += fmaxf(a[i], 0.f) * wv[h]; } \
+            if (kt == qt) { _Pragma("unroll") for (int i = 0; i < 4; ++i) if (4 * g + i > n) sc[i] = -INFINITY; } \
+            *(LAS f32x4*)(SC + n * SC_LD + kt * 16 + 4 * g) = sc; } } } while (0)
+        if (ntw > 0) {
+            const int ng = (ntw + 1) >> 1;
+            P1_LOAD(ka, 0);
+            for (int g0 = 0; g0 < ng; g0 += 2) {
+                if (g0 + 1 < ng) P1_LOAD(kbv, g0 + 1);
+                P1_COMP(ka, g0);
+                if (g0 + 1 >= ng) break;
+                if (g0 + 2 < ng) P1_LOAD(ka, g0 + 2);
+                P1_COMP(kbv, g0 + 1);
+            }
         }
+#undef P1_LOAD
+#undef P1_COMP
     }
     __syncthreads();
 #pragma unroll 1
@@ -450,49 +465,51 @@
         const int srow = tid >> 3, sch = tid & 7;
         const bf16* kg = KA + (size_t)(b * SEQ + srow) * 64 + sch * 8;
         const bf16* vg = VAT + (size_t)(b * 64 + srow) * 2048 + sch * 8;
-        u32x4 rk = *(const u32x4*)kg, rv = *(const u32x4*)vg;
-        *(LAS u32x4*)(KT + srow * TLD + sch * 8) = rk; *(LAS u32x4*)(VTT + srow * TLD + sch * 8) = rv;
+        u32x4 rkA = *(const u32x4*)kg, rvA = *(const u32x4*)vg, rkB = rkA, rvB = rvA;
+        if (nT > 1) { rkB = *(const u32x4*)(kg + 4096); rvB = *(const u32x4*)(vg + 64); }
+        *(LAS u32x4*)(KT + srow * TLD + sch * 8) = rkA; *(LAS u32x4*)(VTT + srow * TLD + sch * 8) = rvA;
         __syncthreads();
-        for (int T = 0; T < nT; ++T) {
-            const int buf = T & 1;
-            if (T + 1 < nT) { rk = *(const u32x4*)(kg + (size_t)(T + 1) * 4096); rv = *(const u32x4*)(vg + (T + 1) * 64); }
-            const LAS bf16* kt = KT + buf * 64 * TLD; const LAS bf16* vt = VTT + buf * 64 * TLD;
-            const unsigned long long mw = MK[n * 32 + T];
-#pragma unroll
-            for (int kb2 = 0; kb2 < 2; ++kb2) {
-                f32x4 st[2];
-#pragma unroll
-                for (int tt = 0; tt < 2; ++tt) { const LAS bf16* kp = kt + (32 * kb2 + 16 * tt + n) * TLD + 8 * g;
-                    const bf16x8 k0 = *(const LAS bf16x8*)kp, k1 = *(const LAS bf16x8*)(kp + 32);
-                    st[tt] = MFMA16(k0, qa0, zero4); st[tt] = MFMA16(k1, qa1, st[tt]); }
-                const unsigned hs = (kb2 ? (unsigned)(mw >> 32) : (unsigned)mw) >> (4 * g);
-                float bm = -INFINITY;
-#pragma unroll
-                for (int tt = 0; tt < 2; ++tt)
-#pragma unroll
-                    for (int i = 0; i < 4; ++i) { const bool sel = (hs >> (16 * tt + i)) & 1u; st[tt][i] = sel ? st[tt][i] : -INFINITY; bm = fmaxf(bm, st[tt][i]); }
-                bm = fmaxf(bm, __shfl_xor(bm, 16)); bm = fmaxf(bm, __shfl_xor(bm, 32));
-                const float mn = fmaxf(mrun, bm), alpha = __builtin_amdgcn_exp2f(mrun - mn); mrun = mn;
-                float ps = 0.f;
-#pragma unroll
-                for (int tt = 0; tt < 2; ++tt)
-#pragma unroll
-                    for (int i = 0; i < 4; ++i) { st[tt][i] = __builtin_amdgcn_exp2f(st[tt][i] - mn); ps += st[tt][i]; }
-                lsum = lsum * alpha + ps;
-                u32x4 pw; pw.x = pk2(st[0][0], st[0][1]); pw.y = pk2(st[0][2], st[0][3]); pw.z = pk2(st[1][0], st[1][1]); pw.w = pk2(st[1][2], st[1][3]);
-                const bf16x8 pb = __builtin_bit_cast(bf16x8, pw);
-#pragma unroll
-                for (int dt = 0; dt < 4; ++dt) { const LAS bf16* vp = vt + (16 * dt + n) * TLD + 32 * kb2 + 4 * g;
-                    const u32x2 lo = *(const LAS u32x2*)vp, hi = *(const LAS u32x2*)(vp + 16);
-                    u32x4 vv; vv.x = lo.x; vv.y = lo.y; vv.z = hi.x; vv.w = hi.y;
-                    o[dt] = o[dt] * alpha; o[dt] = MFMA16(__builtin_bit_cast(bf16x8, vv), pb, o[dt]); }
-            }
-            if (T + 1 < nT) { *(LAS u32x4*)(KT + (buf ^ 1) * 64 * TLD + srow * TLD + sch * 8) = rk; *(LAS u32x4*)(VTT + (buf ^ 1) * 64 * TLD + srow * TLD + sch * 8) = rv; }
+#define MIXA_TILE(T, buf) do { \
+            const LAS bf16* kt = KT + (buf) * 64 * TLD; const LAS bf16* vt = VTT + (buf) * 64 * TLD; \
+            const unsigned long long mw = MK[n * 32 + (T)]; \
+            _Pragma("unroll") for (int kb2 = 0; kb2 < 2; ++kb2) { \
+            f32x4 st[2]; \
+            _Pragma("unroll") for (int tt = 0; tt < 2; ++tt) { const LAS bf16* kp = kt + (32 * kb2 + 16 * tt + n) * TLD + 8 * g; \
+            const bf16x8 k0 = *(const LAS bf16x8*)kp, k1 = *(const LAS bf16x8*)(kp + 32); \
+            st[tt] = MFMA16(k0, qa0, zero4); st[tt] = MFMA16(k1, qa1, st[tt]); } \
+            const unsigned hs = (kb2 ? (unsigned)(mw >> 32) : (unsigned)mw) >> (4 * g); \
+            float bm = -INFINITY; \
+            _Pragma("unroll") for (int tt = 0; tt < 2; ++tt) \
+            _Pragma("unroll") for (int i = 0; i < 4; ++i) { const bool sel = (hs >> (16 * tt + i)) & 1u; st[tt][i] = sel ? st[tt][i] : -INFINITY; bm = fmaxf(bm, st[tt][i]); } \
+            bm = fmaxf(bm, __shfl_xor(bm, 16)); bm = fmaxf(bm, __shfl_xor(bm, 32)); \
+            const float mn = fmaxf(mrun, bm), alpha = __builtin_amdgcn_exp2f(mrun - mn); mrun = mn; \
+            float ps = 0.f; \
+            _Pragma("unroll") for (int tt = 0; tt < 2; ++tt) \
+            _Pragma("unroll") for (int i = 0; i < 4; ++i) { st[tt][i] = __builtin_amdgcn_exp2f(st[tt][i] - mn); ps += st[tt][i]; } \
+            lsum = lsum * alpha + ps; \
+            u32x4 pw; pw.x = pk2(st[0][0], st[0][1]); pw.y = pk2(st[0][2], st[0][3]); pw.z = pk2(st[1][0], st[1][1]); pw.w = pk2(st[1][2], st[1][3]); \
+            const bf16x8 pb = __builtin_bit_cast(bf16x8, pw); \
+            _Pragma("unroll") for (int dt = 0; dt < 4; ++dt) { const LAS bf16* vp = vt + (16 * dt + n) * TLD + 32 * kb2 + 4 * g; \
+            const u32x2 lo = *(const LAS u32x2*)vp, hi = *(const LAS u32x2*)(vp + 16); \
+            u32x4 vv; vv.x = lo.x; vv.y = lo.y; vv.z = hi.x; vv.w = hi.y; \
+            o[dt] = o[dt] * alpha; o[dt] = MFMA16(__builtin_bit_cast(bf16x8, vv), pb, o[dt]); } \
+            } \
+        } while (0)
+        for (int T0 = 0; T0 < nT; T0 += 2) {
+            if (T0 + 2 < nT) { rkA = *(const u32x4*)(kg + (size_t)(T0 + 2) * 4096); rvA = *(const u32x4*)(vg + (T0 + 2) * 64); }
+            MIXA_TILE(T0, 0);
+            if (T0 + 1 < nT) { *(LAS u32x4*)(KT + 64 * TLD + srow * TLD + sch * 8) = rkB; *(LAS u32x4*)(VTT + 64 * TLD + srow * TLD + sch * 8) = rvB; }
+            __syncthreads();
+            if (T0 + 1 >= nT) break;
+            if (T0 + 3 < nT) { rkB = *(const u32x4*)(kg + (size_t)(T0 + 3) * 4096); rvB = *(const u32x4*)(vg + (T0 + 3) * 64); }
+            MIXA_TILE(T0 + 1, 1);
+            if (T0 + 2 < nT) { *(LAS u32x4*)(KT + srow * TLD + sch * 8) = rkA; *(LAS u32x4*)(VTT + srow * TLD + sch * 8) = rvA; }
             __syncthreads();
         }
+#undef MIXA_TILE
         lsum += __shfl_xor(lsum, 16); lsum += __shfl_xor(lsum, 32);
         const float inv = 1.0f / lsum;
-        bf16* orow = QA + (size_t)(rowbase + n) * 512 + w * 64 + 4 * g;
+        bf16* orow = YA + (size_t)(rowbase + n) * 512 + w * 64 + 4 * g;
 #pragma unroll
         for (int dt = 0; dt < 4; ++dt) { u32x2 ww; ww.x = pk2(o[dt][0] * inv, o[dt][1] * inv); ww.y = pk2(o[dt][2] * inv, o[dt][3] * inv); *(u32x2*)(orow + dt * 16) = ww; }
     }
@@ -694,6 +711,74 @@
     __syncthreads();
 }
 
+#define XB_TMO      128
+#define XB_XCNT(j)  (256  + 64 * (j))
+#define XB_XSUB(j)  (1280 + 64 * (j))
+#define XB_XGEN(j)  (2304 + 64 * (j))
+#define XB_TOP      3328
+#define XB_TOPGEN   3392
+#define XCD_BAR_WORDS 3456
+#define XB_SPIN_CAP (1u << 18)
+
+__device__ __forceinline__ unsigned xb_ld(unsigned* p)              { return __hip_atomic_load(p, __ATOMIC_RELAXED, __HIP_MEMORY_SCOPE_AGENT); }
+__device__ __forceinline__ unsigned xb_add(unsigned* p, unsigned v) { return __hip_atomic_fetch_add(p, v, __ATOMIC_RELAXED, __HIP_MEMORY_SCOPE_AGENT); }
+__device__ __forceinline__ unsigned xb_xcc_id() { return (unsigned)__builtin_amdgcn_s_getreg((3 << 11) | 20) & 0xFu; }
+#define XB_SPIN(cond, bar) do { unsigned _sp = 0; while (cond) { __builtin_amdgcn_s_sleep(1); \
+    if ((++_sp & 255u) == 0u) { if (xb_ld(&(bar)[XB_TMO])) break; if (_sp > XB_SPIN_CAP) { atomicAdd(&(bar)[XB_TMO], 1u); break; } } } } while (0)
+
+struct XcdBarrier {
+    unsigned* bar; unsigned x;
+    volatile LAS unsigned* st;
+};
+
+__device__ __forceinline__ XcdBarrier xcd_barrier_post(unsigned* bar, volatile LAS unsigned* st) {
+    XcdBarrier b; b.bar = bar; b.x = xb_xcc_id(); b.st = st;
+    if (threadIdx.x == 0) (void)xb_add(&bar[XB_XCNT(b.x)], 1u);
+    return b;
+}
+__device__ __forceinline__ void xcd_barrier_complete(unsigned* bar, unsigned x, unsigned& nloc, unsigned& nx) {
+    const unsigned G = gridDim.x * gridDim.y * gridDim.z;
+    unsigned sum, cnt, mine, sp = 0u;
+    for (;;) {
+        sum = 0u; cnt = 0u; mine = 0u;
+#pragma unroll
+        for (unsigned j = 0; j < 16; ++j) { const unsigned c = xb_ld(&bar[XB_XCNT(j)]); sum += c; cnt += (c > 0u) ? 1u : 0u; mine = (j == x) ? c : mine; }
+        if (sum == G) break;
+        __builtin_amdgcn_s_sleep(1);
+        if ((++sp & 255u) == 0u) { if (xb_ld(&bar[XB_TMO])) break; if (sp > XB_SPIN_CAP) { atomicAdd(&bar[XB_TMO], 1u); break; } }
+    }
+    nloc = mine > 0u ? mine : 1u; nx = cnt > 0u ? cnt : 1u;
+}
+
+__device__ __forceinline__ void xcd_barrier(const XcdBarrier& b) {
+    asm volatile("s_waitcnt vmcnt(0)" ::: "memory");
+    __syncthreads();
+    if (threadIdx.x == 0) {
+        unsigned* bar = b.bar;
+        __builtin_amdgcn_s_waitcnt(0);
+        unsigned nloc = b.st[0], nx = b.st[1];
+        if (nloc == 0u) { xcd_barrier_complete(bar, b.x, nloc, nx); b.st[0] = nloc; b.st[1] = nx; }
+        const unsigned old = xb_add(&bar[XB_XSUB(b.x)], 1u);
+        const unsigned gen = old / nloc;
+        if (old + 1u == (gen + 1u) * nloc) {
+            __builtin_amdgcn_fence(__ATOMIC_RELEASE, "agent");
+            asm volatile("s_waitcnt vmcnt(0)" ::: "memory");
+            const unsigned og = xb_add(&bar[XB_TOP], 1u);
+            const unsigned tg = og / nx;
+            if (og + 1u == (tg + 1u) * nx) xb_add(&bar[XB_TOPGEN], 1u);
+            else XB_SPIN(xb_ld(&bar[XB_TOPGEN]) == tg, bar);
+            __builtin_amdgcn_fence(__ATOMIC_ACQUIRE, "agent");
+            xb_add(&bar[XB_XGEN(b.x)], 1u);
+            asm volatile("s_waitcnt vmcnt(0)" ::: "memory");
+        } else {
+            XB_SPIN(xb_ld(&bar[XB_XGEN(b.x)]) == gen, bar);
+            __builtin_amdgcn_fence(__ATOMIC_ACQUIRE, "agent");
+            asm volatile("s_waitcnt vmcnt(0)" ::: "memory");
+        }
+    }
+    __syncthreads();
+}
+
 __global__ void __launch_bounds__(NTHR, 2) fwd_kernel(Args args) {
     extern __shared__ __attribute__((aligned(16))) unsigned char lds_raw[];
     LAS unsigned char* lds = (LAS unsigned char*)lds_raw;
@@ -704,14 +789,22 @@
     const int gt = bx * NTHR + tid, NGT = G * NTHR;
     unsigned char* ws = args.ws;
     const int lo = args.ph_lo, hi = args.ph_hi;
+#ifndef GEMM_REP
+#define GEMM_REP 1
+#endif
 #ifndef PH_MASK
 #define PH_MASK 0xfff
 #endif
 #define IN(k) (((PH_MASK >> (k)) & 1) && lo <= (k) && (k) < hi)
-#define SEAM(k) do { if (IN(k) && IN((k) + 1)) { asm volatile("s_waitcnt vmcnt(0) lgkmcnt(0)" ::: "memory"); grid.sync(); \
-    if (tid == 0) { __builtin_amdgcn_fence(__ATOMIC_ACQUIRE, "agent"); asm volatile("s_waitcnt vmcnt(0)" ::: "memory"); } __syncthreads(); } } while (0)
-    float* OUT = args.out;
-#define PHASE_PTRS() unsigned char* wsb = ws; asm volatile("" : "+s"(wsb)); \
+#define SEAM(k) do { if (IN(k) && IN((k) + 1)) { if ((k) == 0) { asm volatile("s_waitcnt vmcnt(0) lgkmcnt(0)" ::: "memory"); grid.sync(); \
+    if (tid == 0) { __builtin_amdgcn_fence(__ATOMIC_ACQUIRE, "agent"); asm volatile("s_waitcnt vmcnt(0)" ::: "memory"); } __syncthreads(); } else { xcd_barrier(xbar); } } } while (0)
+    volatile LAS unsigned* xst = (volatile LAS unsigned*)(lds + LDS_BYTES - 64);
+    if (tid < 2) xst[tid] = 0u;
+    __syncthreads();
+    XcdBarrier xbar = xcd_barrier_post((unsigned*)ws, xst);
+    float* OUT = (float*)(GAS float*)args.out;
+#define INP(k) ((const float*)(const GAS float*)args.in[k])
+#define PHASE_PTRS() unsigned char* wsb0 = ws; asm volatile("" : "+s"(wsb0)); GAS unsigned char* wsb = (GAS unsigned char*)wsb0; \
     bf16* WinT = (bf16*)(wsb + WS_WIN); bf16* WgaT = (bf16*)(wsb + WS_WGA); bf16* WgbT = (bf16*)(wsb + WS_WGB); bf16* WuaT = (bf16*)(wsb + WS_WUA); bf16* WubT = (bf16*)(wsb + WS_WUB); \
     bf16* WoutT = (bf16*)(wsb + WS_WOUT); bf16* Wff1T = (bf16*)(wsb + WS_WFF1); bf16* Wff2T = (bf16*)(wsb + WS_WFF2); bf16* WpgT = (bf16*)(wsb + WS_WPG); bf16* WppT = (bf16*)(wsb + WS_WPP); \
     float* COS = (float*)(wsb + WS_COS); float* SIN = (float*)(wsb + WS_SIN); float* WI = (float*)(wsb + WS_WI); float* IG = (float*)(wsb + WS_IG); float* LF = (float*)(wsb + WS_LF); \
@@ -720,14 +813,14 @@
     bf16* XB = (bf16*)(wsb + WS_XB); bf16* PB = (bf16*)(wsb + WS_PB); bf16* QA = (bf16*)(wsb + WS_QA); bf16* QI = (bf16*)(wsb + WS_QI); bf16* MLQK = (bf16*)(wsb + WS_MLQK); \
     bf16* MLV = (bf16*)(wsb + WS_MLV); bf16* MLO = (bf16*)(wsb + WS_MLO); bf16* QC = (bf16*)(wsb + WS_QC); bf16* DC = (bf16*)(wsb + WS_DC); \
     bf16* TMP = (bf16*)(wsb + WS_TMP); bf16* MRG = (bf16*)(wsb + WS_MRG); bf16* H1 = (bf16*)(wsb + WS_H1); bf16* HF = (bf16*)(wsb + WS_HF); bf16* RB = (bf16*)(wsb + WS_RB); \
-    float* PROJ = (float*)(wsb + WS_PROJ); bf16* CST = (bf16*)(wsb + WS_CST); float* NST = (float*)(wsb + WS_NST); (void)CST; (void)NST; \
+    float* PROJ = (float*)(wsb + WS_PROJ); bf16* YA = (bf16*)(wsb + WS_YA); (void)YA; bf16* CST = (bf16*)(wsb + WS_CST); float* NST = (float*)(wsb + WS_NST); (void)CST; (void)NST; \
     (void)WinT; (void)WgaT; (void)WgbT; (void)WuaT; (void)WubT; (void)WoutT; (void)Wff1T; (void)Wff2T; (void)WpgT; (void)WppT; (void)COS; (void)SIN; (void)WI; (void)IG; (void)LF; (void)KA; (void)KI; (void)VAT; \
     (void)BCUM; (void)CS; (void)MST; (void)DN; (void)XB; (void)PB; (void)QA; (void)QI; (void)MLQK; (void)MLV; (void)MLO; (void)QC; (void)DC; (void)TMP; (void)MRG; (void)H1; (void)HF; (void)RB; (void)PROJ
 #define LAUNDER_I(v) asm volatile("" : "+s"(v))
 
     if (IN(0)) { PHASE_PTRS();
         LAS float* scr = (LAS float*)(lds + wave * 16384);
-        const float* w_in = args.in[I_WIN]; const float* x = args.in[I_X];
+        const float* w_in = INP(I_WIN); const float* x = INP(I_X);
         constexpr int I_A = 16 * (NWIN / 32), I_G = 16 * 32, I_U = 8 * 32, I_O = 16 * 32, I_1 = 16 * 128, I_2 = 64 * 32, I_PG = 16 * 32, I_PP = 4 * 32;
         constexpr int NITEMS = I_A + 2 * I_G + 2 * I_U + I_O + I_1 + I_2 + I_PG + I_PP;
         for (int it = gw; it < NITEMS; it += NGW) {
@@ -735,51 +828,66 @@
             if (r < I_A) { transpose_item(w_in, 1024, WIN_LD, WinT, NWIN, scr, r, lane, [](int n) { return win_src(n); }); continue; } r -= I_A;
             if (r < I_G) { transpose_item(w_in, 1024, WIN_LD, WgaT, 1024, scr, r, lane, [](int n) { return 3280 + n; }); continue; } r -= I_G;
             if (r < I_G) { transpose_item(w_in, 1024, WIN_LD, WgbT, 1024, scr, r, lane, [](int n) { return 4304 + n; }); continue; } r -= I_G;
-            if (r < I_U) { transpose_item(args.in[I_WUA], 512, 1024, WuaT, 1024, scr, r, lane, [](int n) { return n; }); continue; } r -= I_U;
-            if (r < I_U) { transpose_item(args.in[I_WUB], 512, 1024, WubT, 1024, scr, r, lane, [](int n) { return n; }); continue; } r -= I_U;
-            if (r < I_O) { transpose_item(args.in[I_WOUT], 1024, 1024, WoutT, 1024, scr, r, lane, [](int n) { return n; }); continue; } r -= I_O;
-            if (r < I_1) { transpose_item(args.in[I_WFF1], 1024, 4096, Wff1T, 4096, scr, r, lane, [](int n) { return n; }); continue; } r -= I_1;
-            if (r < I_2) { transpose_item(args.in[I_WFF2], 4096, 1024, Wff2T, 1024, scr, r, lane, [](int n) { return n; }); continue; } r -= I_2;
-            if (r < I_PG) { transpose_item(args.in[I_WPG], 1024, 1024, WpgT, 1024, scr, r, lane, [](int n) { return n; }); continue; } r -= I_PG;
-            transpose_item(args.in[I_WPP], 256, 1024, WppT, 1024, scr, r, lane, [](int n) { return n; });
+            if (r < I_U) { transpose_item(INP(I_WUA), 512, 1024, WuaT, 1024, scr, r, lane, [](int n) { return n; }); continue; } r -= I_U;
+            if (r < I_U) { transpose_item(INP(I_WUB), 512, 1024, WubT, 1024, scr, r, lane, [](int n) { return n; }); continue; } r -= I_U;
+            if (r < I_O) { transpose_item(INP(I_WOUT), 1024, 1024, WoutT, 1024, scr, r, lane, [](int n) { return n; }); continue; } r -= I_O;
+            if (r < I_1) { transpose_item(INP(I_WFF1), 1024, 4096, Wff1T, 4096, scr, r, lane, [](int n) { return n; }); continue; } r -= I_1;
+            if (r < I_2) { transpose_item(INP(I_WFF2), 4096, 1024, Wff2T, 1024, scr, r, lane, [](int n) { return n; }); continue; } r -= I_2;
+            if (r < I_PG) { transpose_item(INP(I_WPG), 1024, 1024, WpgT, 1024, scr, r, lane, [](int n) { return n; }); continue; } r -= I_PG;
+            transpose_item(INP(I_WPP), 256, 1024, WppT, 1024, scr, r, lane, [](int n) { return n; });
         }
-        for (int i = gt; i < M * D / 8; i += NGT) { const f32x4 a = ((const f32x4*)x)[2 * i], b = ((const f32x4*)x)[2 * i + 1];
-            u32x4 o; o.x = pk2(a[0], a[1]); o.y = pk2(a[2], a[3]); o.z = pk2(b[0], b[1]); o.w = pk2(b[2], b[3]); ((u32x4*)XB)[i] = o; }
-        { const float* p = args.in[I_P];
-            for (int i = gt; i < M * PLE / 8; i += NGT) { const f32x4 a = ((const f32x4*)p)[2 * i], b = ((const f32x4*)p)[2 * i + 1];
-                u32x4 o; o.x = pk2(a[0], a[1]); o.y = pk2(a[2], a[3]); o.z = pk2(b[0], b[1]); o.w = pk2(b[2], b[3]); ((u32x4*)PB)[i] = o; } }
-        { const int* pos = (const int*)args.in[I_POS];
+        { const f32x4* xs = (const f32x4*)x; u32x4* xd = (u32x4*)XB;
+            for (int i = gt; i < M * D / 8; i += 4 * NGT) { f32x4 a[4], b[4];
+#pragma unroll
+                for (int k = 0; k < 4; ++k) { a[k] = xs[2 * (i + k * NGT)]; b[k] = xs[2 * (i + k * NGT) + 1]; }
+#pragma unroll
+                for (int k = 0; k < 4; ++k) { u32x4 o; o.x = pk2(a[k][0], a[k][1]); o.y = pk2(a[k][2], a[k][3]); o.z = pk2(b[k][0], b[k][1]); o.w = pk2(b[k][2], b[k][3]); xd[i + k * NGT] = o; } } }
+        { const f32x4* ps = (const f32x4*)INP(I_P); u32x4* pd = (u32x4*)PB;
+            for (int i = gt; i < M * PLE / 8; i += 4 * NGT) { f32x4 a[4], b[4];
+#pragma unroll
+                for (int k = 0; k < 4; ++k) { a[k] = ps[2 * (i + k * NGT)]; b[k] = ps[2 * (i + k * NGT) + 1]; }
+#pragma unroll
+                for (int k = 0; k < 4; ++k) { u32x4 o; o.x = pk2(a[k][0], a[k][1]); o.y = pk2(a[k][2], a[k][3]); o.z = pk2(b[k][0], b[k][1]); o.w = pk2(b[k][2], b[k][3]); pd[i + k * NGT] = o; } } }
+        { const int* pos = (const int*)INP(I_POS);
             for (int i = gt; i < M * 32; i += NGT) { const int m = i >> 5, f = i & 31; const double a = (double)pos[m] * INVF[f] * 0.15915494309189535;
                 const float rev = (float)(a - floor(a)); COS[i] = __builtin_amdgcn_cosf(rev); SIN[i] = __builtin_amdgcn_sinf(rev); } }
     }
     SEAM(0);
     if (IN(1)) { PHASE_PTRS();
         int Kv = D; LAUNDER_I(Kv); pg8::Gemm gm{XB, WinT, M, NWIN, Kv}; pg8::StaticOrder S; S.init(M, NWIN, G, bx);
-        EpiWin E{QA, QI, KA, KI, VAT, MLQK, MLV, MLO, WI, IG, LF, COS, SIN, args.in[I_BIG], args.in[I_BFG]};
+        EpiWin E{QA, QI, KA, KI, VAT, MLQK, MLV, MLO, WI, IG, LF, COS, SIN, INP(I_BIG), INP(I_BFG)};
         pg8::gemm_phase<EpiWin, pg8::StaticOrder, true, true>(lds, gm, S, E);
     }
     SEAM(1);
     if (IN(2)) { PHASE_PTRS();
 #ifdef NO_MIXA
-        for (int i = gt; i < M * 512 / 8; i += NGT) ((u32x4*)QA)[i] = (u32x4){0u, 0u, 0u, 0u};
+        for (int i = gt; i < M * 512 / 8; i += NGT) ((u32x4*)YA)[i] = (u32x4){0u, 0u, 0u, 0u};
 #else
         for (int pr = bx; pr < NB * 64; pr += G) { const int b = pr >> 6, j = pr & 63;
-            mixa_unit(QI, KI, WI, QA, KA, VAT, lds, b, 127 - j);
-            mixa_unit(QI, KI, WI, QA, KA, VAT, lds, b, j); }
-#endif
-        for (int u = bx; u < 2048; u += G) m1_unit(MLQK, MLV, IG, LF, args.in[I_CONVW], args.in[I_CONVB], QC, DC, DN, BCUM, CS, lds, u);
+            mixa_unit(QI, KI, WI, QA, YA, KA, VAT, lds, b, 127 - j);
+            mixa_unit(QI, KI, WI, QA, YA, KA, VAT, lds, b, j); }
+#endif
+#ifdef DUPMIXA
+        for (int pr = bx; pr < NB * 64; pr += G) { const int b = pr >> 6, j = pr & 63;
+            mixa_unit(QI, KI, WI, QA, YA, KA, VAT, lds, b, 127 - j);
+            mixa_unit(QI, KI, WI, QA, YA, KA, VAT, lds, b, j); }
+#endif
+        for (int u = bx; u < 2048; u += G) m1_unit(MLQK, MLV, IG, LF, INP(I_CONVW), INP(I_CONVB), QC, DC, DN, BCUM, CS, lds, u);
     }
     SEAM(2);
     if (IN(3)) { PHASE_PTRS();
         for (int item = gt; item < 64 * 2048; item += NGT) { const int bh = item >> 11, rem = item & 2047;
             float st[8] = {0.f, 0.f, 0.f, 0.f, 0.f, 0.f, 0.f, 0.f}; float m = 0.f;
-#pragma unroll 4
-            for (int c = 0; c < 32; ++c) { const float bl = CS[(bh * 32 + c) * 2], mg = CS[(bh * 32 + c) * 2 + 1];
-                const float mn = fmaxf(bl + m, mg), a = __expf(bl + m - mn), s = __expf(mg - mn); m = mn;
-                const u32x4 d = *(const u32x4*)(DC + (size_t)(bh * 32 + c) * 16384 + rem * 8);
-                u32x4 o; o.x = pk2(st[0], st[1]); o.y = pk2(st[2], st[3]); o.z = pk2(st[4], st[5]); o.w = pk2(st[6], st[7]); *(u32x4*)(CST + (size_t)(bh * 32 + c) * 16384 + rem * 8) = o;
-                st[0] = a * st[0] + s * bflo(d.x); st[1] = a * st[1] + s * bfhi(d.x); st[2] = a * st[2] + s * bflo(d.y); st[3] = a * st[3] + s * bfhi(d.y);
-                st[4] = a * st[4] + s * bflo(d.z); st[5] = a * st[5] + s * bfhi(d.z); st[6] = a * st[6] + s * bflo(d.w); st[7] = a * st[7] + s * bfhi(d.w); } }
+            const bf16* src = DC + (size_t)(bh * 32) * 16384 + rem * 8; bf16* dst = CST + (size_t)(bh * 32) * 16384 + rem * 8;
+#pragma unroll 1
+            for (int c0 = 0; c0 < 32; c0 += 8) { u32x4 dv[8]; float bl[8], mg[8];
+#pragma unroll
+                for (int k = 0; k < 8; ++k) { dv[k] = *(const u32x4*)(src + (size_t)(c0 + k) * 16384); bl[k] = CS[(bh * 32 + c0 + k) * 2]; mg[k] = CS[(bh * 32 + c0 + k) * 2 + 1]; }
+#pragma unroll
+                for (int k = 0; k < 8; ++k) { const float mn = fmaxf(bl[k] + m, mg[k]), a = __expf(bl[k] + m - mn), sg = __expf(mg[k] - mn); m = mn; const u32x4 d = dv[k];
+                    u32x4 o; o.x = pk2(st[0], st[1]); o.y = pk2(st[2], st[3]); o.z = pk2(st[4], st[5]); o.w = pk2(st[6], st[7]); *(u32x4*)(dst + (size_t)(c0 + k) * 16384) = o;
+                    st[0] = a * st[0] + sg * bflo(d.x); st[1] = a * st[1] + sg * bfhi(d.x); st[2] = a * st[2] + sg * bflo(d.y); st[3] = a * st[3] + sg * bfhi(d.y);
+                    st[4] = a * st[4] + sg * bflo(d.z); st[5] = a * st[5] + sg * bfhi(d.z); st[6] = a * st[6] + sg * bflo(d.w); st[7] = a * st[7] + sg * bfhi(d.w); } } }
         for (int item = gt; item < 64 * 128; item += NGT) { const int bh = item >> 7, dd = item & 127; float st = 0.f, m = 0.f;
             for (int c = 0; c < 32; ++c) { const float bl = CS[(bh * 32 + c) * 2], mg = CS[(bh * 32 + c) * 2 + 1];
                 if (dd == 0) MST[bh * 32 + c] = m;
@@ -788,33 +896,47 @@
     }
     SEAM(3);
     if (IN(4)) { PHASE_PTRS();
-        for (int u = bx; u < 2048; u += G) m3_unit(QC, MLV, MLO, IG, BCUM, MST, CST, NST, args.in[I_MLNG], lds, u);
+        for (int u = bx; u < 2048; u += G) m3_unit(QC, MLV, MLO, IG, BCUM, MST, CST, NST, INP(I_MLNG), lds, u);
     }
     SEAM(4);
     if (IN(5)) { PHASE_PTRS();
         pg8::StaticOrder S; S.init(M, D, G, bx);
         { int Kv = D; LAUNDER_I(Kv); pg8::Gemm gm{XB, WgaT, M, D, Kv}; EpiB<0> E{TMP, nullptr, nullptr, nullptr, D}; pg8::gemm_phase<EpiB<0>, pg8::StaticOrder, true, true>(lds, gm, S, E); }
-        { int Kv = 512; LAUNDER_I(Kv); pg8::Gemm gm{QA, WuaT, M, D, Kv}; EpiB<1> E{nullptr, OUT, TMP, nullptr, D}; pg8::gemm_phase<EpiB<1>, pg8::StaticOrder, true, true>(lds, gm, S, E); }
+        { int Kv = 512; LAUNDER_I(Kv); pg8::Gemm gm{YA, WuaT, M, D, Kv}; EpiB<1> E{nullptr, OUT, TMP, nullptr, D}; pg8::gemm_phase<EpiB<1>, pg8::StaticOrder, true, true>(lds, gm, S, E); }
         { int Kv = D; LAUNDER_I(Kv); pg8::Gemm gm{XB, WgbT, M, D, Kv}; EpiB<0> E{TMP, nullptr, nullptr, nullptr, D}; pg8::gemm_phase<EpiB<0>, pg8::StaticOrder, true, true>(lds, gm, S, E); }
         { int Kv = 512; LAUNDER_I(Kv); pg8::Gemm gm{MLV, WubT, M, D, Kv}; EpiB<2> E{MRG, nullptr, TMP, OUT, D}; pg8::gemm_phase<EpiB<2>, pg8::StaticOrder, true, true>(lds, gm, S, E); }
     }
     SEAM(5);
     if (IN(6)) { PHASE_PTRS();
         pg8::StaticOrder S; S.init(M, D, G, bx);
-        int Kv = D; LAUNDER_I(Kv); pg8::Gemm gm{MRG, WoutT, M, D, Kv}; EpiF<0> E{OUT, nullptr, args.in[I_X], nullptr, D}; pg8::gemm_phase<EpiF<0>, pg8::StaticOrder, true, true>(lds, gm, S, E);
+        int Kv = D; LAUNDER_I(Kv); pg8::Gemm gm{MRG, WoutT, M, D, Kv}; EpiF<0> E{OUT, nullptr, INP(I_X), nullptr, D}; pg8::gemm_phase<EpiF<0>, pg8::StaticOrder, true, true>(lds, gm, S, E);
     }
     SEAM(6);
-    if (IN(7)) { PHASE_PTRS(); for (int m = gw; m < M; m += NGW) ln_row<true>(OUT + (size_t)m * D, args.in[I_LN1G], args.in[I_LN1B], nullptr, H1 + (size_t)m * D, lane); }
+    if (IN(7)) { PHASE_PTRS(); for (int m = gw; m < M / 2; m += NGW) ln_row2<true>(OUT + (size_t)m * D, OUT + (size_t)(m + M / 2) * D, INP(I_LN1G), INP(I_LN1B), nullptr, nullptr, H1 + (size_t)m * D, H1 + (size_t)(m + M / 2) * D, lane); }
     SEAM(7);
     if (IN(8)) { PHASE_PTRS();
         pg8::StaticOrder S; S.init(M, FF, G, bx);
         int Kv = D; LAUNDER_I(Kv); pg8::Gemm gm{H1, Wff1T, M, FF, Kv}; EpiB<3> E{HF, nullptr, nullptr, nullptr, FF}; pg8::gemm_phase<EpiB<3>, pg8::StaticOrder, true, true>(lds, gm, S, E);
     }
+#ifdef DUP89
+    SEAM(8);
+    if (IN(8) && true) { PHASE_PTRS();
+        pg8::StaticOrder S; S.init(M, FF, G, bx);
+        int Kv = D; LAUNDER_I(Kv); pg8::Gemm gm{H1, Wff1T, M, FF, Kv}; EpiB<3> E{HF, nullptr, nullptr, nullptr, FF}; pg8::gemm_phase<EpiB<3>, pg8::StaticOrder, true, true>(lds, gm, S, E);
+    }
+#endif
     SEAM(8);
     if (IN(9)) { PHASE_PTRS();
         pg8::StaticOrder S; S.init(M, D, G, bx);
         int Kv = FF; LAUNDER_I(Kv); pg8::Gemm gm{HF, Wff2T, M, D, Kv}; EpiF<1> E{OUT, RB, nullptr, H1, D}; pg8::gemm_phase<EpiF<1>, pg8::StaticOrder, true, true>(lds, gm, S, E);
     }
+#ifdef DUP89
+    SEAM(9);
+    if (IN(9) && true) { PHASE_PTRS();
+        pg8::StaticOrder S; S.init(M, D, G, bx);
+        int Kv = FF; LAUNDER_I(Kv); pg8::Gemm gm{HF, Wff2T, M, D, Kv}; EpiF<1> E{OUT, RB, nullptr, H1, D}; pg8::gemm_phase<EpiF<1>, pg8::StaticOrder, true, true>(lds, gm, S, E);
+    }
+#endif
     SEAM(9);
     if (IN(10)) { PHASE_PTRS();
         pg8::StaticOrder S; S.init(M, D, G, bx);
@@ -826,7 +948,7 @@
 #endif
     }
     SEAM(10);
-    if (IN(11)) { PHASE_PTRS(); for (int m = gw; m < M; m += NGW) ln_row<false>(OUT + (size_t)m * D, args.in[I_LN2G], args.in[I_LN2B], OUT + (size_t)m * D, nullptr, lane); }
+    if (IN(11)) { PHASE_PTRS(); for (int m = gw; m < M / 2; m += NGW) ln_row2<false>(OUT + (size_t)m * D, OUT + (size_t)(m + M / 2) * D, INP(I_LN2G), INP(I_LN2B), OUT + (size_t)m * D, OUT + (size_t)(m + M / 2) * D, nullptr, nullptr, lane); }
 #undef IN
 #undef SEAM
 }
@@ -844,6 +966,7 @@
         if (grid <= 0) { grid = -1; return; }
     }
     if (grid < 0) return;
+    if (hipMemsetAsync(d_ws, 0, 16384, stream) != hipSuccess) { fprintf(stderr, "kernel_launch: memset failed\n"); return; }
     Args a{};
     for (int i = 0; i < 20; ++i) a.in[i] = (const float*)d_in[i];
     a.out = (float*)d_out; a.ws = (unsigned char*)d_ws;
```

New measurement: 2.147 ms. 11.9% less time.
